# Kernel optimization log

Hardware: AMD Instinct MI355X
Metric: run time of the kernel (lower is better)

Reference implementation:

```python
"""Two layers of a hybrid diffusion / flow-matching backbone over latent tokens with a context prefix.

Inputs:
  x      (BATCH, SEQ, D_MODEL)      noisy latent tokens on a GRID_W-wide latent grid
  c      (BATCH, D_MODEL)           per-sample conditioning (timestep + pooled condition)
  ctx    (BATCH, CTX_LEN, D_MODEL)  context token sequence (no grid, no positions)
  c_ctx  (D_MODEL,)                 learned constant conditioning vector for context tokens
  plus stacked per-layer weights with leading dim DEPTH.
Output:
  (BATCH, SEQ, D_MODEL) latent stream after DEPTH layers.

Each layer: adaLN-modulated pre-RMSNorm -> one combined input projection whose columns are
partitioned among three parallel token mixers (GQA with QK-norm + 2-D axial rotary, MLA with
low-rank KV and decoupled rotary key, FNet-style 2-D Fourier mixing over 4 channel groups) and
three per-branch sigmoid gates -> each branch projected to D_MODEL, gated sum, one output
projection -> adaLN-gated residual; then adaLN-modulated RMSNorm -> SwiGLU FFN -> gated residual.
Context tokens use the same weights, modulated by c_ctx, and only read context tokens; latent
queries attend in one softmax over all context keys plus all latent keys.
"""
import jax, jax.numpy as jnp
from jax import lax

D_MODEL = 1024
BATCH = 8
SEQ = 2048
DEPTH = 2

GRID_W = 64
CTX_LEN = 256
Q_BLOCK = 128
ROPE_THETA = 10000.0
EPS = 1e-6

GQA_HEADS = 8
GQA_KV_HEADS = 2
GQA_GROUP = GQA_HEADS // GQA_KV_HEADS
GQA_HEAD_DIM = 64
GQA_SCALE = GQA_HEAD_DIM ** -0.5
MLA_HEADS = 8
MLA_Q_RANK = 384
MLA_KV_RANK = 256
MLA_NOPE_DIM = 64
MLA_ROPE_DIM = 32
MLA_V_DIM = 64
MLA_SCALE = (MLA_NOPE_DIM + MLA_ROPE_DIM) ** -0.5
MLA_UQ_WIDTH = MLA_HEADS * (MLA_NOPE_DIM + MLA_ROPE_DIM)
MLA_UKV_WIDTH = MLA_HEADS * (MLA_NOPE_DIM + MLA_V_DIM)
FOURIER_GROUPS = 4
FOURIER_GROUP_DIM = 128
FOURIER_WIDTH = FOURIER_GROUPS * FOURIER_GROUP_DIM
N_BRANCH = 3
FFN_HIDDEN = -(-8 * D_MODEL // (3 * 256)) * 256

IN_WIDTHS = (
    GQA_HEADS * GQA_HEAD_DIM,
    GQA_KV_HEADS * GQA_HEAD_DIM,
    GQA_KV_HEADS * GQA_HEAD_DIM,
    MLA_Q_RANK,
    MLA_KV_RANK,
    MLA_ROPE_DIM,
    FOURIER_WIDTH,
    N_BRANCH * D_MODEL,
)
IN_WIDTH = sum(IN_WIDTHS)


def rms_norm(x, g):
    xf = x.astype(jnp.float32)
    y = xf * lax.rsqrt(jnp.mean(xf * xf, axis=-1, keepdims=True) + EPS)
    return (y * g.astype(jnp.float32)).astype(x.dtype)


def modulate(x, g, shift, scale):
    return rms_norm(x, g) * (1 + scale) + shift


def split_in(p):
    idx, acc = [], 0
    for w in IN_WIDTHS[:-1]:
        acc += w
        idx.append(acc)
    return jnp.split(p, idx, axis=-1)


def axial_rope_tables(rows, dim):
    """cos/sin tables (rows*GRID_W, dim): first half of dims encode row, second half column."""
    row_id = jnp.repeat(jnp.arange(rows), GRID_W)
    col_id = jnp.tile(jnp.arange(GRID_W), rows)
    half = dim // 2
    freqs = ROPE_THETA ** (-jnp.arange(0, half, 2, dtype=jnp.float32) / half)

    def axis_angles(pos):
        ang = pos.astype(jnp.float32)[:, None] * freqs[None, :]
        return jnp.concatenate([ang, ang], axis=-1)

    ang = jnp.concatenate([axis_angles(row_id), axis_angles(col_id)], axis=-1)
    return jnp.cos(ang), jnp.sin(ang)


def apply_rope(x, cos, sin):
    """x (B, N, H, dim); rotate-half applied separately within the row half and the column half."""
    dim = x.shape[-1]
    q = dim // 4
    xr = x.reshape(*x.shape[:-1], 2, 2, q)
    rot = jnp.concatenate([-xr[..., 1:2, :], xr[..., 0:1, :]], axis=-2).reshape(x.shape)
    out = x.astype(jnp.float32) * cos[None, :, None, :] + rot.astype(jnp.float32) * sin[None, :, None, :]
    return out.astype(x.dtype)


def attend(q, k, v, scale):
    """Bidirectional softmax attention swept in Q_BLOCK query blocks.
    q (B, N, KV, G, dh), k (B, M, KV, dh), v (B, M, KV, dv) -> (B, N, KV*G*dv)."""
    B, N = q.shape[:2]
    nb = N // Q_BLOCK
    qb = jnp.moveaxis(q.reshape(B, nb, Q_BLOCK, *q.shape[2:]), 1, 0)

    def one_block(qblk):
        s = jnp.einsum('bqkgd,bmkd->bkgqm', qblk, k, preferred_element_type=jnp.float32) * scale
        p = jax.nn.softmax(s, axis=-1).astype(v.dtype)
        return jnp.einsum('bkgqm,bmke->bqkge', p, v)

    o = lax.map(one_block, qb)
    o = jnp.moveaxis(o, 0, 1)
    return o.reshape(B, N, -1)


def gqa_queries(pq, g_q, rope):
    B, N, _ = pq.shape
    q = rms_norm(pq.reshape(B, N, GQA_HEADS, GQA_HEAD_DIM), g_q)
    if rope is not None:
        q = apply_rope(q, *rope)
    return q.reshape(B, N, GQA_KV_HEADS, GQA_GROUP, GQA_HEAD_DIM)


def gqa_keys_values(pk, pv, g_k, rope):
    B, N, _ = pk.shape
    k = rms_norm(pk.reshape(B, N, GQA_KV_HEADS, GQA_HEAD_DIM), g_k)
    if rope is not None:
        k = apply_rope(k, *rope)
    v = pv.reshape(B, N, GQA_KV_HEADS, GQA_HEAD_DIM)
    return k, v


def mla_queries(pcq, g_cq, w_uq, g_qn, g_qr, rope):
    B, N, _ = pcq.shape
    q = (rms_norm(pcq, g_cq) @ w_uq).reshape(B, N, MLA_HEADS, MLA_NOPE_DIM + MLA_ROPE_DIM)
    qn = rms_norm(q[..., :MLA_NOPE_DIM], g_qn)
    qr = rms_norm(q[..., MLA_NOPE_DIM:], g_qr)
    if rope is not None:
        qr = apply_rope(qr, *rope)
    return jnp.concatenate([qn, qr], axis=-1)[:, :, :, None, :]


def mla_keys_values(pckv, pkr, g_ckv, w_ukv, g_kn, g_kr, rope):
    B, N, _ = pckv.shape
    kv = (rms_norm(pckv, g_ckv) @ w_ukv).reshape(B, N, MLA_HEADS, MLA_NOPE_DIM + MLA_V_DIM)
    kn = rms_norm(kv[..., :MLA_NOPE_DIM], g_kn)
    v = kv[..., MLA_NOPE_DIM:]
    kr = rms_norm(pkr, g_kr)[:, :, None, :]
    if rope is not None:
        kr = apply_rope(kr, *rope)
    k = jnp.concatenate([kn, jnp.broadcast_to(kr, (B, N, MLA_HEADS, MLA_ROPE_DIM))], axis=-1)
    return k, v


def fourier_mix(pf):
    """Real part of the orthonormal 2-D DFT over (positions, group channels), per channel group."""
    B, N, _ = pf.shape
    f = pf.astype(jnp.float32).reshape(B, N, FOURIER_GROUPS, FOURIER_GROUP_DIM)
    f = jnp.fft.fft2(f, axes=(1, 3), norm="ortho").real
    return f.reshape(B, N, FOURIER_WIDTH).astype(pf.dtype)


def merge_branches(ya, yb, yc, pg, b_gate, w_br_a, w_br_b, w_br_c, w_out):
    B, N, _ = pg.shape
    g = jax.nn.sigmoid((pg + b_gate).astype(jnp.float32)).astype(ya.dtype)
    g = g.reshape(B, N, N_BRANCH, D_MODEL)
    m = g[:, :, 0] * (ya @ w_br_a) + g[:, :, 1] * (yb @ w_br_b) + g[:, :, 2] * (yc @ w_br_c)
    return m @ w_out


def swiglu(h, w_in, w_out):
    gate, up = jnp.split(h @ w_in, 2, axis=-1)
    return (jax.nn.silu(gate) * up) @ w_out


def setup_inputs(seed: int = 0) -> dict:
    key = jax.random.key(seed)
    ks = jax.random.split(key, 32)
    L, D = DEPTH, D_MODEL
    f32 = jnp.float32

    def w(k, shape, fan_in, gain=1.0):
        return jax.random.normal(k, shape, f32) * (gain * fan_in ** -0.5)

    def gain(k, shape):
        return 1.0 + 0.1 * jax.random.normal(k, shape, f32)

    def bias(k, shape):
        return 0.01 * jax.random.normal(k, shape, f32)

    return {
        "x": jax.random.normal(ks[0], (BATCH, SEQ, D), f32),
        "c": jax.random.normal(ks[1], (BATCH, D), f32),
        "ctx": jax.random.normal(ks[2], (BATCH, CTX_LEN, D), f32),
        "c_ctx": jax.random.normal(ks[3], (D,), f32),
        "w_mod": w(ks[4], (L, D, 6 * D), D, 0.5),
        "b_mod": bias(ks[5], (L, 6 * D)),
        "g_norm1": gain(ks[6], (L, D)),
        "g_norm2": gain(ks[7], (L, D)),
        "w_in": w(ks[8], (L, D, IN_WIDTH), D),
        "g_q_gqa": gain(ks[9], (L, GQA_HEAD_DIM)),
        "g_k_gqa": gain(ks[10], (L, GQA_HEAD_DIM)),
        "g_cq": gain(ks[11], (L, MLA_Q_RANK)),
        "g_ckv": gain(ks[12], (L, MLA_KV_RANK)),
        "w_uq": w(ks[13], (L, MLA_Q_RANK, MLA_UQ_WIDTH), MLA_Q_RANK),
        "w_ukv": w(ks[14], (L, MLA_KV_RANK, MLA_UKV_WIDTH), MLA_KV_RANK),
        "g_q_nope": gain(ks[15], (L, MLA_NOPE_DIM)),
        "g_k_nope": gain(ks[16], (L, MLA_NOPE_DIM)),
        "g_q_rope": gain(ks[17], (L, MLA_ROPE_DIM)),
        "g_k_rope": gain(ks[18], (L, MLA_ROPE_DIM)),
        "b_gate": bias(ks[19], (L, N_BRANCH * D)),
        "w_br_a": w(ks[20], (L, GQA_HEADS * GQA_HEAD_DIM, D), GQA_HEADS * GQA_HEAD_DIM),
        "w_br_b": w(ks[21], (L, MLA_HEADS * MLA_V_DIM, D), MLA_HEADS * MLA_V_DIM),
        "w_br_c": w(ks[22], (L, FOURIER_WIDTH, D), FOURIER_WIDTH),
        "w_out": w(ks[23], (L, D, D), D),
        "w_ffn_in": w(ks[24], (L, D, 2 * FFN_HIDDEN), D),
        "w_ffn_out": w(ks[25], (L, FFN_HIDDEN, D), FFN_HIDDEN),
    }


def reference(x, c, ctx, c_ctx, w_mod, b_mod, g_norm1, g_norm2, w_in, g_q_gqa, g_k_gqa,
              g_cq, g_ckv, w_uq, w_ukv, g_q_nope, g_k_nope, g_q_rope, g_k_rope, b_gate,
              w_br_a, w_br_b, w_br_c, w_out, w_ffn_in, w_ffn_out):
    B, N, D = x.shape
    ROWS = N // GRID_W
    rope_a = axial_rope_tables(ROWS, GQA_HEAD_DIM)
    rope_b = axial_rope_tables(ROWS, MLA_ROPE_DIM)
    silu_c = jax.nn.silu(c)
    silu_cc = jax.nn.silu(c_ctx)
    xc = ctx

    for l in range(DEPTH):
        last = l == DEPTH - 1
        mod = (silu_c @ w_mod[l] + b_mod[l])[:, None, :]
        mod_c = (silu_cc @ w_mod[l] + b_mod[l])[None, None, :]
        sh1, sc1, gt1, sh2, sc2, gt2 = jnp.split(mod, 6, axis=-1)
        csh1, csc1, cgt1, csh2, csc2, cgt2 = jnp.split(mod_c, 6, axis=-1)

        h = modulate(x, g_norm1[l], sh1, sc1)
        hc = modulate(xc, g_norm1[l], csh1, csc1)
        p_q, p_k, p_v, p_cq, p_ckv, p_kr, p_f, p_g = split_in(h @ w_in[l])
        c_q, c_k, c_v, c_cq, c_ckv, c_kr, c_f, c_g = split_in(hc @ w_in[l])

        kc_a, vc_a = gqa_keys_values(c_k, c_v, g_k_gqa[l], None)
        kc_b, vc_b = mla_keys_values(c_ckv, c_kr, g_ckv[l], w_ukv[l], g_k_nope[l], g_k_rope[l], None)

        q_a = gqa_queries(p_q, g_q_gqa[l], rope_a)
        k_a, v_a = gqa_keys_values(p_k, p_v, g_k_gqa[l], rope_a)
        ya = attend(q_a, jnp.concatenate([kc_a, k_a], axis=1),
                    jnp.concatenate([vc_a, v_a], axis=1), GQA_SCALE)
        q_b = mla_queries(p_cq, g_cq[l], w_uq[l], g_q_nope[l], g_q_rope[l], rope_b)
        k_b, v_b = mla_keys_values(p_ckv, p_kr, g_ckv[l], w_ukv[l], g_k_nope[l], g_k_rope[l], rope_b)
        yb = attend(q_b, jnp.concatenate([kc_b, k_b], axis=1),
                    jnp.concatenate([vc_b, v_b], axis=1), MLA_SCALE)
        yc = fourier_mix(p_f)

        x_new = x + gt1 * merge_branches(ya, yb, yc, p_g, b_gate[l], w_br_a[l], w_br_b[l],
                                         w_br_c[l], w_out[l])
        x_new = x_new + gt2 * swiglu(modulate(x_new, g_norm2[l], sh2, sc2), w_ffn_in[l], w_ffn_out[l])

        if not last:
            qc_a = gqa_queries(c_q, g_q_gqa[l], None)
            yca = attend(qc_a, kc_a, vc_a, GQA_SCALE)
            qc_b = mla_queries(c_cq, g_cq[l], w_uq[l], g_q_nope[l], g_q_rope[l], None)
            ycb = attend(qc_b, kc_b, vc_b, MLA_SCALE)
            ycc = fourier_mix(c_f)
            xc = xc + cgt1 * merge_branches(yca, ycb, ycc, c_g, b_gate[l], w_br_a[l], w_br_b[l],
                                            w_br_c[l], w_out[l])
            xc = xc + cgt2 * swiglu(modulate(xc, g_norm2[l], csh2, csc2), w_ffn_in[l], w_ffn_out[l])

        x = x_new

    return x
```

## Files before the change

kernel.hip:

```cpp
#include <hip/hip_runtime.h>
#include <hip/hip_cooperative_groups.h>
#include <cstdint>
#include <cstdio>
namespace cg = cooperative_groups;

#ifndef MK_MULTI
#define MK_MULTI 0
#endif

#define LAS __attribute__((address_space(3)))
typedef unsigned short bf16;
typedef short bf16x8 __attribute__((ext_vector_type(8)));
typedef short s16x4 __attribute__((ext_vector_type(4)));
typedef float f32x2 __attribute__((ext_vector_type(2)));
typedef float f32x4 __attribute__((ext_vector_type(4)));
typedef float f32x16 __attribute__((ext_vector_type(16)));
typedef unsigned u32x2 __attribute__((ext_vector_type(2)));
typedef unsigned u32x4 __attribute__((ext_vector_type(4)));
typedef __bf16 bf16x2_t __attribute__((ext_vector_type(2)));

constexpr int DM = 1024, NB = 8, SEQ = 2048, CTX = 256, NKEY = CTX + SEQ;
constexpr int ML = NB * SEQ, MC = NB * CTX, MT = ML + MC;
constexpr int INW = 5024, NINP = 5120;
constexpr int FFH = 2816;
constexpr float EPS = 1e-6f;
constexpr float LOG2E = 1.4426950408889634f;
constexpr float C2A = 0.125f * LOG2E;
constexpr float C2B = 0.10206207261596577f * LOG2E;
constexpr int NWAVES = 8, NTHR = 512;

constexpr size_t MiB = 1u << 20, KiB = 1024;
constexpr size_t O_CTL = 0;
constexpr size_t O_MOD = 256 * KiB;
constexpr size_t O_ROPEA = 704 * KiB;
constexpr size_t O_ROPEB = 712 * KiB;
constexpr size_t O_STATCQ = 1 * MiB;
constexpr size_t O_STATCKV = O_STATCQ + (size_t)MT * 8 * 4;
constexpr size_t O_DN = 2 * MiB;
constexpr size_t O_DN256 = O_DN + 16 * MiB;
constexpr size_t O_DFTC = O_DN256 + 256 * KiB;
constexpr size_t O_W = O_DN + 16 * MiB + 512 * KiB;
constexpr size_t O_WIN = O_W;
constexpr size_t O_WUQ = O_WIN + (size_t)NINP * 1024 * 2;
constexpr size_t O_WUKV = O_WUQ + 768 * 384 * 2;
constexpr size_t O_WBR = O_WUKV + 1024 * 256 * 2;
constexpr size_t O_WOUT = O_WBR + 1024 * 1536 * 2;
constexpr size_t O_XC = O_W + 16 * MiB + 256 * KiB;
constexpr size_t O_HB = O_XC + 8 * MiB;
constexpr size_t O_PF = O_HB + 36 * MiB;
constexpr size_t O_QA = O_PF + 18 * MiB;
constexpr size_t O_QBN = O_QA + 18 * MiB;
constexpr size_t O_QBR = O_QBN + 18 * MiB;
constexpr size_t O_WFI = O_QA;
constexpr size_t O_WFO = O_WFI + (size_t)5632 * 1024 * 2;
constexpr size_t O_G = O_QBR + 9 * MiB;
constexpr size_t O_CQ = O_G;
constexpr size_t O_CKV = O_CQ + (size_t)MT * 384 * 2;
constexpr size_t O_KA = O_CKV + (size_t)MT * 256 * 2;
constexpr size_t O_VA = O_KA + (size_t)NB * NKEY * 128 * 2;
constexpr size_t O_KB = O_VA + (size_t)NB * NKEY * 128 * 2;
constexpr size_t O_VB = O_KB + (size_t)NB * NKEY * 768 * 2;
constexpr size_t O_ZT1 = O_VB + (size_t)NB * NKEY * 512 * 2;
constexpr size_t O_END = O_ZT1 + 32 * MiB;
static_assert(O_END <= 256 * MiB, "d_ws map exceeds 256 MiB");
static_assert(O_WOUT + 2 * MiB <= O_XC, "W region");
static_assert(O_WFO + (size_t)1024 * 2816 * 2 <= O_G, "ffn weights overlay");
static_assert(O_G + (size_t)MT * 3072 * 2 <= O_END, "gates overlay");
static_assert(O_DFTC + 64 * KiB <= O_W, "dft region");
static_assert(O_STATCKV + (size_t)MT * 4 * 4 <= O_DN, "stats region");

__device__ __forceinline__ unsigned cvtpk(float lo, float hi) { f32x2 v = {lo, hi}; bf16x2_t b = __builtin_convertvector(v, bf16x2_t); return __builtin_bit_cast(unsigned, b); }
__device__ __forceinline__ u32x2 pk4(f32x4 v) { u32x2 r; r.x = cvtpk(v[0], v[1]); r.y = cvtpk(v[2], v[3]); return r; }
__device__ __forceinline__ float bf2f(unsigned short h) { return __uint_as_float((unsigned)h << 16); }
__device__ __forceinline__ f32x4 unpk4(u32x2 w) { f32x4 r; r[0] = __uint_as_float(w.x << 16); r[1] = __uint_as_float(w.x & 0xffff0000u); r[2] = __uint_as_float(w.y << 16); r[3] = __uint_as_float(w.y & 0xffff0000u); return r; }
__device__ __forceinline__ u32x4 pk8(f32x4 a, f32x4 b) { u32x4 r; r.x = cvtpk(a[0], a[1]); r.y = cvtpk(a[2], a[3]); r.z = cvtpk(b[0], b[1]); r.w = cvtpk(b[2], b[3]); return r; }
__device__ __forceinline__ unsigned q8(float g) { return (unsigned)__builtin_rintf(__builtin_fminf(__builtin_fmaxf(g * 255.0f, 1.0f), 255.0f)); }
__device__ __forceinline__ unsigned q8x4(f32x4 g) { return q8(g[0]) | (q8(g[1]) << 8) | (q8(g[2]) << 16) | (q8(g[3]) << 24); }
__device__ __forceinline__ f32x4 uq8x4(unsigned w) { f32x4 r; r[0] = (float)(w & 0xffu); r[1] = (float)((w >> 8) & 0xffu); r[2] = (float)((w >> 16) & 0xffu); r[3] = (float)(w >> 24); return r; }
__device__ __forceinline__ float wave_sum(float v) {
#pragma unroll
    for (int o = 1; o < 64; o <<= 1) v += __shfl_xor(v, o);
    return v;
}
__device__ __forceinline__ float fq_sum(float v) { v += __shfl_xor(v, 16); v += __shfl_xor(v, 32); return v; }
__device__ __forceinline__ float sigmoidf_(float x) { return __builtin_amdgcn_rcpf(1.0f + __expf(-x)); }

namespace pg8 {
constexpr int BM = 256, BK = 64, HALF = 128, HTB = HALF * BK * 2, STAGE_BYTES = 8 * HTB, NXCD = 8, WGM = 8;
__host__ __device__ __forceinline__ int lds_byte(int r, int c) { const int st = (r >> 4) * 2 + (c >> 5), rr = r & 15, cc = c & 31, ob = rr * 64 + cc * 2; return st * 1024 + (ob ^ (((ob >> 9) & 1) << 5)); }
__host__ __device__ __forceinline__ void stage_rc(int b, int& R, int& C) { const int st = b / 1024, sb = b % 1024, swz = sb ^ (((sb >> 9) & 1) << 5); R = (st >> 1) * 16 + swz / 64; C = (st & 1) * 32 + (swz % 64) / 2; }

struct Unit { int pm, pn, kb; const char* A; const char* B; };
struct Gemm { int lda, ldb, K; };

__device__ __forceinline__ void tile_order(int L, int nM, int nN, int& pm, int& pn) {
    const int nwg = nM * nN; int wgid = L;
    { const int q = nwg / NXCD, r = nwg % NXCD, xcd = wgid % NXCD, off = wgid / NXCD; wgid = (xcd < r ? xcd * (q + 1) : r * (q + 1) + (xcd - r) * q) + off; }
    const int nig = WGM * nN, gid = wgid / nig, fm = gid * WGM, gsz = (nM - fm) < WGM ? (nM - fm) : WGM;
    pm = fm + ((wgid % nig) % gsz); pn = (wgid % nig) / gsz;
}

template <class Epi, class Sched>
__device__ __forceinline__ void gemm_phase(LAS unsigned char* lds, const Gemm g, const Sched& S, const Epi& E) {
    int tid = threadIdx.x; asm volatile("" : "+v"(tid));
    const int wid = __builtin_amdgcn_readfirstlane(tid >> 6), lane = tid & 63, wr = wid >> 2, wc = wid & 3, fr = lane & 15, fq = lane >> 4;
    int nt = g.K / BK; asm volatile("" : "+s"(nt));
    unsigned voffA, voffB;
    { int R, C; stage_rc(tid * 16, R, C); voffA = (unsigned)(R * g.lda + C) * 2u; voffB = (unsigned)(R * g.ldb + C) * 2u; }
    const size_t pieceA = (size_t)64 * g.lda * 2, pieceB = (size_t)64 * g.ldb * 2;
    const size_t kstep = (size_t)(BK * 2);
    const size_t hstepA = (size_t)HALF * g.lda * 2, hstepB = (size_t)HALF * g.ldb * 2;
    const unsigned ldsw = (unsigned)wid * 1024u;
    const int aoff = lds_byte(wr * 64 + fr, fq * 8), boff = lds_byte(wc * 32 + fr, fq * 8);
#define PG8_SA(b, h) (((b) * 2 + (h)) * HTB)
#define PG8_SB(b, h) ((4 + (b) * 2 + (h)) * HTB)
#define PG8_STAGE_A(bufoff, gbase) do { _Pragma("unroll") for (int _i = 0; _i < 2; ++_i) \
        __builtin_amdgcn_global_load_lds((const unsigned*)((const char*)(gbase) + _i * pieceA + voffA), (LAS unsigned*)(lds + (bufoff) + ldsw + _i * 8192), 16, 0, 0); } while (0)
#define PG8_STAGE_B(bufoff, gbase) do { _Pragma("unroll") for (int _i = 0; _i < 2; ++_i) \
        __builtin_amdgcn_global_load_lds((const unsigned*)((const char*)(gbase) + _i * pieceB + voffB), (LAS unsigned*)(lds + (bufoff) + ldsw + _i * 8192), 16, 0, 0); } while (0)
#define PG8_LDA(dst, b, h) do { _Pragma("unroll") for (int m = 0; m < 4; ++m) _Pragma("unroll") for (int k = 0; k < 2; ++k) dst[m][k] = *(const LAS bf16x8*)(lds + PG8_SA(b, h) + aoff + m * 2048 + k * 1024); } while (0)
#define PG8_LDB(dst, b, h) do { _Pragma("unroll") for (int n = 0; n < 2; ++n) _Pragma("unroll") for (int k = 0; k < 2; ++k) dst[n][k] = *(const LAS bf16x8*)(lds + PG8_SB(b, h) + boff + n * 2048 + k * 1024); } while (0)
#define PG8_MMA(ai, bj, At, Bt) do { __builtin_amdgcn_s_setprio(1); _Pragma("unroll") for (int m = 0; m < 4; ++m) _Pragma("unroll") for (int n = 0; n < 2; ++n) _Pragma("unroll") for (int k = 0; k < 2; ++k) \
        acc[ai][bj][m][n] = __builtin_amdgcn_mfma_f32_16x16x32_bf16(Bt[n][k], At[m][k], acc[ai][bj][m][n], 0, 0, 0); __builtin_amdgcn_s_setprio(0); } while (0)
#define PG8_WAIT_V(n) asm volatile("s_waitcnt vmcnt(" #n ")" ::: "memory")
#define PG8_WAIT_L(n) asm volatile("s_waitcnt lgkmcnt(" #n ")" ::: "memory")
#define PG8_BAR __builtin_amdgcn_s_barrier()
#define PG8_SCHED __builtin_amdgcn_sched_barrier(0)
    Unit cur, nxt; int ui = 0;
    if (!S.next(0, cur)) return;
    f32x4 acc[2][2][4][2];
#pragma unroll
    for (int a = 0; a < 2; ++a)
#pragma unroll
        for (int b = 0; b < 2; ++b)
#pragma unroll
            for (int m = 0; m < 4; ++m)
#pragma unroll
                for (int n = 0; n < 2; ++n) acc[a][b][m][n] = (f32x4){0.f, 0.f, 0.f, 0.f};
    bf16x8 At[4][2], B0[2][2], B1[2][2];
    const char* cA = cur.A; const char* cB = cur.B;
    PG8_STAGE_B(PG8_SB(0, 0), cB); PG8_STAGE_B(PG8_SB(0, 1), cB + hstepB); PG8_STAGE_A(PG8_SA(0, 0), cA); PG8_STAGE_A(PG8_SA(0, 1), cA + hstepA);
    if (wr == 1) PG8_BAR;
    PG8_WAIT_V(2); PG8_BAR;
    PG8_STAGE_B(PG8_SB(1, 0), cB + kstep); PG8_STAGE_A(PG8_SA(1, 0), cA + kstep); PG8_STAGE_B(PG8_SB(1, 1), cB + hstepB + kstep);
    PG8_WAIT_V(6); PG8_BAR;
    for (;;) {
        const bool has_next = S.next(ui + 1, nxt);
        const char* nA = has_next ? nxt.A : cA; const char* nB = has_next ? nxt.B : cB;
        for (int t = 0; t < nt; t += 2) {
            const bool last = (t == nt - 2);
            const char* a1 = cA + (size_t)(t + 1) * kstep;
            const char* a2 = last ? nA : cA + (size_t)(t + 2) * kstep; const char* b2 = last ? nB : cB + (size_t)(t + 2) * kstep;
            const char* a3 = a2 + kstep; const char* b3 = b2 + kstep;
            PG8_LDB(B0, 0, 0); PG8_LDB(B1, 0, 1); PG8_SCHED; PG8_LDA(At, 0, 0); PG8_STAGE_A(PG8_SA(1, 1), a1 + hstepA);
            PG8_WAIT_V(8); PG8_WAIT_L(0); PG8_BAR; PG8_MMA(0, 0, At, B0); PG8_MMA(0, 1, At, B1); PG8_BAR; PG8_SCHED;
            PG8_LDA(At, 0, 1); PG8_STAGE_B(PG8_SB(0, 0), b2); PG8_STAGE_B(PG8_SB(0, 1), b2 + hstepB); PG8_STAGE_A(PG8_SA(0, 0), a2);
            PG8_WAIT_V(8); PG8_WAIT_L(0); PG8_BAR; PG8_MMA(1, 0, At, B0); PG8_MMA(1, 1, At, B1); PG8_BAR; PG8_SCHED;
            PG8_LDB(B0, 1, 0); PG8_LDB(B1, 1, 1); PG8_SCHED; PG8_LDA(At, 1, 0); PG8_STAGE_A(PG8_SA(0, 1), a2 + hstepA);
            PG8_WAIT_V(8); PG8_WAIT_L(0); PG8_BAR; PG8_MMA(0, 0, At, B0); PG8_MMA(0, 1, At, B1); PG8_BAR; PG8_SCHED;
            PG8_LDA(At, 1, 1); PG8_STAGE_B(PG8_SB(1, 0), b3); PG8_STAGE_B(PG8_SB(1, 1), b3 + hstepB); PG8_STAGE_A(PG8_SA(1, 0), a3);
            PG8_WAIT_V(8); PG8_WAIT_L(0); PG8_BAR; PG8_MMA(1, 0, At, B0); PG8_MMA(1, 1, At, B1); PG8_BAR; PG8_SCHED;
        }
        if (wr == 0) PG8_BAR;
        const bool carry = E(acc, cur, wr, wc, fr, fq);
        if (!has_next) break;
        if (!carry) {
#pragma unroll
            for (int a = 0; a < 2; ++a)
#pragma unroll
                for (int b = 0; b < 2; ++b)
#pragma unroll
                    for (int m = 0; m < 4; ++m)
#pragma unroll
                        for (int n = 0; n < 2; ++n) acc[a][b][m][n] = (f32x4){0.f, 0.f, 0.f, 0.f};
        }
        cur = nxt; cA = nA; cB = nB; ++ui;
        if (wr == 1) PG8_BAR;
    }
    PG8_WAIT_V(0);
    PG8_BAR;
#undef PG8_SA
#undef PG8_SB
#undef PG8_STAGE_A
#undef PG8_STAGE_B
#undef PG8_LDA
#undef PG8_LDB
#undef PG8_MMA
#undef PG8_WAIT_V
#undef PG8_WAIT_L
#undef PG8_BAR
#undef PG8_SCHED
}
}
using pg8::Unit; using pg8::Gemm;

typedef f32x4 Acc[2][2][4][2];

struct RectSched {
    int nM, nN, pm0, G, c, nkb; unsigned long long pnmap;
    const char* A0; size_t dA1, dA2; const char* B; size_t strideAm, strideBn, strideBk;
    __device__ __forceinline__ bool next(int i, Unit& u) const {
        const int ti = i / nkb, kb = i - ti * nkb; const long L = (long)ti * G + c; if (L >= (long)nM * nN) return false;
        int pm, pn; pg8::tile_order((int)L, nM, nN, pm, pn);
        if (pnmap != ~0ull) pn = (int)((pnmap >> (4 * pn)) & 15ull);
        u.pm = pm + pm0; u.pn = pn; u.kb = kb;
        u.A = A0 + (size_t)(kb == 1) * dA1 + (size_t)(kb == 2) * dA2 + (size_t)u.pm * strideAm; u.B = B + (size_t)pn * strideBn + (size_t)kb * strideBk; return true;
    }
};

struct RowInfo { bool ctx; int b; int tok0; };
__device__ __forceinline__ RowInfo row_info(int pm) { RowInfo r; r.ctx = pm >= 64; r.b = r.ctx ? pm - 64 : pm >> 3; r.tok0 = r.ctx ? 0 : (pm & 7) * 256; return r; }

template <bool NORM>
__device__ __forceinline__ void head64(const f32x4 (&a)[2][2], const f32x4 (&g)[2][2], float scale, bool rope, int row_id, int col_id, const float* ropeA, int fq, f32x4 (&o)[2][2]) {
    f32x4 v[2][2];
    if (NORM) {
        float ss = 0.f;
#pragma unroll
        for (int bj = 0; bj < 2; ++bj)
#pragma unroll
            for (int n = 0; n < 2; ++n) { const f32x4 x = a[bj][n]; ss += (x[0] * x[0] + x[1] * x[1]) + (x[2] * x[2] + x[3] * x[3]); }
        ss = fq_sum(ss);
        const float rstd = rsqrtf(ss * (1.0f / 64.0f) + EPS);
#pragma unroll
        for (int bj = 0; bj < 2; ++bj)
#pragma unroll
            for (int n = 0; n < 2; ++n) v[bj][n] = a[bj][n] * rstd * g[bj][n];
    } else {
#pragma unroll
        for (int bj = 0; bj < 2; ++bj)
#pragma unroll
            for (int n = 0; n < 2; ++n) v[bj][n] = a[bj][n];
    }
    if (rope) {
#pragma unroll
        for (int bj = 0; bj < 2; ++bj) {
            const int pos = bj ? col_id : row_id;
            const f32x4 cs = *(const f32x4*)(ropeA + pos * 16 + 4 * fq), sn = *(const f32x4*)(ropeA + 1024 + pos * 16 + 4 * fq);
            o[bj][0] = (v[bj][0] * cs - v[bj][1] * sn) * scale; o[bj][1] = (v[bj][1] * cs + v[bj][0] * sn) * scale;
        }
    } else {
#pragma unroll
        for (int bj = 0; bj < 2; ++bj)
#pragma unroll
            for (int n = 0; n < 2; ++n) o[bj][n] = v[bj][n] * scale;
    }
}
__device__ __forceinline__ void rope32(const f32x4 (&a)[2], const float* g, float scale, bool rope, int row_id, int col_id, const float* ropeB, int fq, f32x4 (&o)[2]) {
    float ss = 0.f;
#pragma unroll
    for (int n = 0; n < 2; ++n) { const f32x4 x = a[n]; ss += (x[0] * x[0] + x[1] * x[1]) + (x[2] * x[2] + x[3] * x[3]); }
    ss = fq_sum(ss);
    const float rstd = rsqrtf(ss * (1.0f / 32.0f) + EPS);
    const int d0 = 16 * (fq >> 1) + 4 * (fq & 1);
    f32x4 v[2];
#pragma unroll
    for (int n = 0; n < 2; ++n) v[n] = a[n] * rstd * *(const f32x4*)(g + d0 + 8 * n);
    if (rope) {
        const int pos = (fq >> 1) ? col_id : row_id;
        const f32x4 cs = *(const f32x4*)(ropeB + pos * 8 + 4 * (fq & 1)), sn = *(const f32x4*)(ropeB + 512 + pos * 8 + 4 * (fq & 1));
        o[0] = (v[0] * cs - v[1] * sn) * scale; o[1] = (v[1] * cs + v[0] * sn) * scale;
    } else { o[0] = v[0] * scale; o[1] = v[1] * scale; }
}

struct EpiIn {
    bf16 *QA, *KA, *VA, *CQ, *CKV, *KB, *PF, *G; float *stat_cq, *stat_ckv;
    const float *gq, *gk, *gkr, *bgate, *ropeA, *ropeB;
    __device__ __forceinline__ bool operator()(Acc& acc, const Unit& u, int wr, int wc, int fr_, int fq_) const {
        int fr = fr_, fq = fq_; asm volatile("" : "+v"(fr), "+v"(fq));
        const RowInfo ri = row_info(u.pm); const bool rope = !ri.ctx;
        const int pn = u.pn;
        if (pn <= 2) {
            const bool isv = (pn == 2 && wc >= 2), isk = (pn == 2 && wc < 2);
            const float* gsrc = (pn < 2) ? gq : gk;
            f32x4 g[2][2];
#pragma unroll
            for (int bj = 0; bj < 2; ++bj)
#pragma unroll
                for (int n = 0; n < 2; ++n) g[bj][n] = *(const f32x4*)(gsrc + 32 * bj + 16 * n + 4 * fq);
#pragma unroll
            for (int ai = 0; ai < 2; ++ai)
#pragma unroll
                for (int m = 0; m < 4; ++m) {
                    const int rt = 128 * ai + 64 * wr + 16 * m + fr;
                    const int row_id = (ri.tok0 + 128 * ai + 64 * wr) >> 6, col_id = 16 * m + fr;
                    f32x4 a[2][2], o[2][2];
#pragma unroll
                    for (int bj = 0; bj < 2; ++bj)
#pragma unroll
                        for (int n = 0; n < 2; ++n) a[bj][n] = acc[ai][bj][m][n];
                    bf16* dst;
                    if (pn < 2) { head64<true>(a, g, C2A, rope, row_id, col_id, ropeA, fq, o); dst = QA + (size_t)(u.pm * 256 + rt) * 512 + (4 * pn + wc) * 64; }
                    else {
                        const size_t key = (size_t)ri.b * NKEY + (ri.ctx ? rt : 256 + ri.tok0 + rt);
                        if (isk) { head64<true>(a, g, 1.0f, rope, row_id, col_id, ropeA, fq, o); dst = KA + key * 128 + wc * 64; }
                        else { head64<false>(a, g, 1.0f, false, 0, 0, ropeA, fq, o); dst = VA + key * 128 + (wc - 2) * 64; }
                    }
#pragma unroll
                    for (int bj = 0; bj < 2; ++bj)
#pragma unroll
                        for (int n = 0; n < 2; ++n) *(u32x2*)(dst + 32 * bj + 16 * n + 4 * fq) = pk4(o[bj][n]);
                }
            (void)isv;
        } else if (pn == 3 || pn == 5) {
            bf16* dstb = (pn == 3) ? CQ : CKV; const int ld = (pn == 3) ? 384 : 256;
            float* st = (pn == 3) ? stat_cq : stat_ckv; const int sld = (pn == 3) ? 8 : 4;
#pragma unroll
            for (int ai = 0; ai < 2; ++ai)
#pragma unroll
                for (int m = 0; m < 4; ++m) {
                    const size_t row = (size_t)u.pm * 256 + 128 * ai + 64 * wr + 16 * m + fr; float ss = 0.f;
#pragma unroll
                    for (int bj = 0; bj < 2; ++bj) { const f32x4 x = acc[ai][bj][m][0], y = acc[ai][bj][m][1];
                        ss += (x[0] * x[0] + x[1] * x[1]) + (x[2] * x[2] + x[3] * x[3]) + (y[0] * y[0] + y[1] * y[1]) + (y[2] * y[2] + y[3] * y[3]);
                        *(u32x4*)(dstb + row * ld + 128 * bj + 32 * wc + 8 * fq) = pk8(x, y); }
                    ss = fq_sum(ss);
                    if (fq == 0) st[row * sld + wc] = ss;
                }
        } else if (pn == 4) {
            f32x4 gk0[2]; (void)gk0;
#pragma unroll
            for (int ai = 0; ai < 2; ++ai)
#pragma unroll
                for (int m = 0; m < 4; ++m) {
                    const int rt = 128 * ai + 64 * wr + 16 * m + fr; const size_t row = (size_t)u.pm * 256 + rt; float ss = 0.f;
                    { const f32x4 x = acc[ai][0][m][0], y = acc[ai][0][m][1];
                      ss += (x[0] * x[0] + x[1] * x[1]) + (x[2] * x[2] + x[3] * x[3]) + (y[0] * y[0] + y[1] * y[1]) + (y[2] * y[2] + y[3] * y[3]);
                      *(u32x4*)(CQ + row * 384 + 256 + 32 * wc + 8 * fq) = pk8(x, y); }
                    ss = fq_sum(ss);
                    if (fq == 0) stat_cq[row * 8 + 4 + wc] = ss;
                    if (wc == 0) {
                        const int row_id = (ri.tok0 + 128 * ai + 64 * wr) >> 6, col_id = 16 * m + fr;
                        f32x4 a[2], o[2]; a[0] = acc[ai][1][m][0]; a[1] = acc[ai][1][m][1];
                        rope32(a, gkr, 1.0f, rope, row_id, col_id, ropeB, fq, o);
                        const size_t key = (size_t)ri.b * NKEY + (ri.ctx ? rt : 256 + ri.tok0 + rt);
                        bf16* dst = KB + key * 768 + 64 + 16 * (fq >> 1) + 4 * (fq & 1);
                        const u32x2 w0 = pk4(o[0]), w1 = pk4(o[1]);
#pragma unroll
                        for (int h = 0; h < 8; ++h) { *(u32x2*)(dst + h * 96) = w0; *(u32x2*)(dst + h * 96 + 8) = w1; }
                    }
                }
        } else if (pn < 8) {
#pragma unroll
            for (int ai = 0; ai < 2; ++ai)
#pragma unroll
                for (int m = 0; m < 4; ++m) {
                    const size_t row = (size_t)u.pm * 256 + 128 * ai + 64 * wr + 16 * m + fr;
#pragma unroll
                    for (int bj = 0; bj < 2; ++bj) *(u32x4*)(PF + row * 512 + (pn - 6) * 256 + 128 * bj + 32 * wc + 8 * fq) = pk8(acc[ai][bj][m][0], acc[ai][bj][m][1]);
                }
        } else {
            const int c0 = (pn - 8) * 256 + 32 * wc + 8 * fq;
            f32x4 bv[2][2];
#pragma unroll
            for (int bj = 0; bj < 2; ++bj)
#pragma unroll
                for (int n = 0; n < 2; ++n) bv[bj][n] = *(const f32x4*)(bgate + c0 + 128 * bj + 4 * n);
            unsigned char* G8 = (unsigned char*)G;
#pragma unroll
            for (int ai = 0; ai < 2; ++ai)
#pragma unroll
                for (int m = 0; m < 4; ++m) {
                    const size_t row = (size_t)u.pm * 256 + 128 * ai + 64 * wr + 16 * m + fr;
#pragma unroll
                    for (int bj = 0; bj < 2; ++bj) { u32x2 w;
#pragma unroll
                        for (int n = 0; n < 2; ++n) { f32x4 x = acc[ai][bj][m][n] + bv[bj][n];
                            x[0] = sigmoidf_(x[0]); x[1] = sigmoidf_(x[1]); x[2] = sigmoidf_(x[2]); x[3] = sigmoidf_(x[3]);
                            if (n == 0) w.x = q8x4(x); else w.y = q8x4(x); }
                        *(u32x2*)(G8 + row * 3072 + c0 + 128 * bj) = w; }
                }
        }
        return false;
    }
};

struct EpiUq {
    bf16 *QBN, *QBR; const float *stat_cq, *gqn, *gqr, *ropeB;
    __device__ __forceinline__ bool operator()(Acc& acc, const Unit& u, int wr, int wc, int fr_, int fq_) const {
        int fr = fr_, fq = fq_; asm volatile("" : "+v"(fr), "+v"(fq));
        const RowInfo ri = row_info(u.pm); const bool rope = !ri.ctx;
        f32x4 g[2][2];
#pragma unroll
        for (int bj = 0; bj < 2; ++bj)
#pragma unroll
            for (int n = 0; n < 2; ++n) g[bj][n] = *(const f32x4*)(gqn + 32 * bj + 16 * n + 4 * fq);
#pragma unroll
        for (int ai = 0; ai < 2; ++ai)
#pragma unroll
            for (int m = 0; m < 4; ++m) {
                const int rt = 128 * ai + 64 * wr + 16 * m + fr; const size_t row = (size_t)u.pm * 256 + rt;
                const f32x4 s0 = *(const f32x4*)(stat_cq + row * 8), s1 = *(const f32x4*)(stat_cq + row * 8 + 4);
                const float rs = rsqrtf(((s0[0] + s0[1]) + (s0[2] + s0[3]) + (s1[0] + s1[1]) + (s1[2] + s1[3])) * (1.0f / 384.0f) + EPS);
                if (u.pn < 2) {
                    f32x4 a[2][2], o[2][2];
#pragma unroll
                    for (int bj = 0; bj < 2; ++bj)
#pragma unroll
                        for (int n = 0; n < 2; ++n) a[bj][n] = acc[ai][bj][m][n] * rs;
                    head64<true>(a, g, C2B, false, 0, 0, ropeB, fq, o);
                    bf16* dst = QBN + row * 512 + (4 * u.pn + wc) * 64;
#pragma unroll
                    for (int bj = 0; bj < 2; ++bj)
#pragma unroll
                        for (int n = 0; n < 2; ++n) *(u32x2*)(dst + 32 * bj + 16 * n + 4 * fq) = pk4(o[bj][n]);
                } else {
                    const int row_id = (ri.tok0 + 128 * ai + 64 * wr) >> 6, col_id = 16 * m + fr;
#pragma unroll
                    for (int bj = 0; bj < 2; ++bj) {
                        f32x4 a[2], o[2]; a[0] = acc[ai][bj][m][0] * rs; a[1] = acc[ai][bj][m][1] * rs;
                        rope32(a, gqr, C2B, rope, row_id, col_id, ropeB, fq, o);
                        bf16* dst = QBR + row * 256 + (4 * bj + wc) * 32 + 16 * (fq >> 1) + 4 * (fq & 1);
                        *(u32x2*)(dst) = pk4(o[0]); *(u32x2*)(dst + 8) = pk4(o[1]);
                    }
                }
            }
        return false;
    }
};

struct EpiUkv {
    bf16 *KB, *VB; const float *stat_ckv, *gkn;
    __device__ __forceinline__ bool operator()(Acc& acc, const Unit& u, int wr, int wc, int fr_, int fq_) const {
        int fr = fr_, fq = fq_; asm volatile("" : "+v"(fr), "+v"(fq));
        const RowInfo ri = row_info(u.pm);
        f32x4 g[2][2];
#pragma unroll
        for (int bj = 0; bj < 2; ++bj)
#pragma unroll
            for (int n = 0; n < 2; ++n) g[bj][n] = *(const f32x4*)(gkn + 32 * bj + 16 * n + 4 * fq);
#pragma unroll
        for (int ai = 0; ai < 2; ++ai)
#pragma unroll
            for (int m = 0; m < 4; ++m) {
                const int rt = 128 * ai + 64 * wr + 16 * m + fr; const size_t row = (size_t)u.pm * 256 + rt;
                const f32x4 s0 = *(const f32x4*)(stat_ckv + row * 4);
                const float rs = rsqrtf(((s0[0] + s0[1]) + (s0[2] + s0[3])) * (1.0f / 256.0f) + EPS);
                const size_t key = (size_t)ri.b * NKEY + (ri.ctx ? rt : 256 + ri.tok0 + rt);
                f32x4 a[2][2], o[2][2];
#pragma unroll
                for (int bj = 0; bj < 2; ++bj)
#pragma unroll
                    for (int n = 0; n < 2; ++n) a[bj][n] = acc[ai][bj][m][n] * rs;
                bf16* dst;
                if (u.pn < 2) { head64<true>(a, g, 1.0f, false, 0, 0, gkn, fq, o); dst = KB + key * 768 + (4 * u.pn + wc) * 96; }
                else { head64<false>(a, g, 1.0f, false, 0, 0, gkn, fq, o); dst = VB + key * 512 + (4 * (u.pn - 2) + wc) * 64; }
#pragma unroll
                for (int bj = 0; bj < 2; ++bj)
#pragma unroll
                    for (int n = 0; n < 2; ++n) *(u32x2*)(dst + 32 * bj + 16 * n + 4 * fq) = pk4(o[bj][n]);
            }
        return false;
    }
};

struct EpiStore {
    bf16* O; int ld;
    __device__ __forceinline__ bool operator()(Acc& acc, const Unit& u, int wr, int wc, int fr_, int fq_) const {
        int fr = fr_, fq = fq_; asm volatile("" : "+v"(fr), "+v"(fq));
#pragma unroll
        for (int ai = 0; ai < 2; ++ai)
#pragma unroll
            for (int m = 0; m < 4; ++m) {
                const size_t row = (size_t)u.pm * 256 + 128 * ai + 64 * wr + 16 * m + fr;
#pragma unroll
                for (int bj = 0; bj < 2; ++bj)
#pragma unroll
                    for (int n = 0; n < 2; ++n) *(u32x2*)(O + row * ld + u.pn * 256 + 128 * bj + 32 * wc + 16 * n + 4 * fq) = pk4(acc[ai][bj][m][n]);
            }
        return false;
    }
};

struct EpiF1 {
    bf16* ZT; int NP;
    __device__ __forceinline__ bool operator()(Acc& acc, const Unit& u, int wr, int wc, int fr_, int fq_) const {
        int fr = fr_, fq = fq_; asm volatile("" : "+v"(fr), "+v"(fq));
        const int b = u.pm >> 2, gch = u.pm & 3;
#pragma unroll
        for (int ai = 0; ai < 2; ++ai)
#pragma unroll
            for (int m = 0; m < 4; ++m) {
                const int ch = gch * 128 + 64 * wr + 16 * m + fr;
                bf16* dst = ZT + ((size_t)b * 512 + ch) * (2 * NP) + ai * NP + u.pn * 256;
#pragma unroll
                for (int bj = 0; bj < 2; ++bj)
#pragma unroll
                    for (int n = 0; n < 2; ++n) *(u32x2*)(dst + 128 * bj + 32 * wc + 16 * n + 4 * fq) = pk4(acc[ai][bj][m][n]);
            }
        return false;
    }
};

struct EpiMerge {
    const unsigned char* G8; bf16* MB;
    __device__ __forceinline__ bool operator()(Acc& acc, const Unit& u, int wr, int wc, int fr_, int fq_) const {
        int fr = fr_, fq = fq_; asm volatile("" : "+v"(fr), "+v"(fq));
        const int kb = u.kb; const int c0 = u.pn * 256 + 32 * wc + 8 * fq;
#pragma unroll
        for (int ai = 0; ai < 2; ++ai)
#pragma unroll
            for (int m = 0; m < 4; ++m) {
                const size_t row = (size_t)u.pm * 256 + 128 * ai + 64 * wr + 16 * m + fr;
                const unsigned char* gp = G8 + row * 3072 + c0;
#pragma unroll
                for (int bj = 0; bj < 2; ++bj) {
                    if (kb < 2) { const u32x2 wa = *(const u32x2*)(gp + kb * 1024 + 128 * bj), wb = *(const u32x2*)(gp + (kb + 1) * 1024 + 128 * bj);
#pragma unroll
                        for (int n = 0; n < 2; ++n) { const f32x4 ga = uq8x4(n ? wa.y : wa.x), gb = uq8x4(n ? wb.y : wb.x);
                            f32x4 r; r[0] = ga[0] * __builtin_amdgcn_rcpf(gb[0]); r[1] = ga[1] * __builtin_amdgcn_rcpf(gb[1]); r[2] = ga[2] * __builtin_amdgcn_rcpf(gb[2]); r[3] = ga[3] * __builtin_amdgcn_rcpf(gb[3]); acc[ai][bj][m][n] *= r; } }
                    else { const u32x2 wc2 = *(const u32x2*)(gp + 2048 + 128 * bj);
                        const f32x4 g0 = uq8x4(wc2.x) * (1.0f / 255.0f), g1 = uq8x4(wc2.y) * (1.0f / 255.0f);
                        *(u32x4*)(MB + row * 1024 + c0 + 128 * bj) = pk8(acc[ai][bj][m][0] * g0, acc[ai][bj][m][1] * g1); }
                }
            }
        return kb < 2;
    }
};

struct EpiRes {
    const float *xin_lat, *xin_ctx; float *xout_lat, *xout_ctx; const float* gate;
    __device__ __forceinline__ bool operator()(Acc& acc, const Unit& u, int wr, int wc, int fr_, int fq_) const {
        int fr = fr_, fq = fq_; asm volatile("" : "+v"(fr), "+v"(fq));
        const RowInfo ri = row_info(u.pm); const int s = ri.ctx ? 8 : ri.b;
        const int c0 = u.pn * 256 + 32 * wc + 4 * fq;
        const float* xin = ri.ctx ? xin_ctx + (size_t)(u.pm - 64) * 256 * 1024 : xin_lat + (size_t)u.pm * 256 * 1024;
        float* xout = ri.ctx ? xout_ctx + (size_t)(u.pm - 64) * 256 * 1024 : xout_lat + (size_t)u.pm * 256 * 1024;
        f32x4 gv[2][2];
#pragma unroll
        for (int bj = 0; bj < 2; ++bj)
#pragma unroll
            for (int n = 0; n < 2; ++n) gv[bj][n] = *(const f32x4*)(gate + s * 6144 + c0 + 128 * bj + 16 * n);
#pragma unroll
        for (int ai = 0; ai < 2; ++ai)
#pragma unroll
            for (int m = 0; m < 4; ++m) {
                const size_t off = (size_t)(128 * ai + 64 * wr + 16 * m + fr) * 1024 + c0;
#pragma unroll
                for (int bj = 0; bj < 2; ++bj)
#pragma unroll
                    for (int n = 0; n < 2; ++n) { const f32x4 xi = *(const f32x4*)(xin + off + 128 * bj + 16 * n); *(f32x4*)(xout + off + 128 * bj + 16 * n) = xi + gv[bj][n] * acc[ai][bj][m][n]; }
                asm volatile("" ::: "memory");
            }
        return false;
    }
};

struct EpiSwiglu {
    bf16* ACT;
    __device__ __forceinline__ bool operator()(Acc& acc, const Unit& u, int wr, int wc, int fr_, int fq_) const {
        int fr = fr_, fq = fq_; asm volatile("" : "+v"(fr), "+v"(fq));
#pragma unroll
        for (int ai = 0; ai < 2; ++ai)
#pragma unroll
            for (int m = 0; m < 4; ++m) {
                const size_t row = (size_t)u.pm * 256 + 128 * ai + 64 * wr + 16 * m + fr;
                f32x4 o[2];
#pragma unroll
                for (int n = 0; n < 2; ++n) { const f32x4 gt = acc[ai][0][m][n], up = acc[ai][1][m][n];
                    o[n][0] = gt[0] * sigmoidf_(gt[0]) * up[0]; o[n][1] = gt[1] * sigmoidf_(gt[1]) * up[1]; o[n][2] = gt[2] * sigmoidf_(gt[2]) * up[2]; o[n][3] = gt[3] * sigmoidf_(gt[3]) * up[3]; }
                *(u32x4*)(ACT + row * FFH + u.pn * 128 + 32 * wc + 8 * fq) = pk8(o[0], o[1]);
            }
        return false;
    }
};

namespace att {
constexpr int KSLOT = 12288, VSLOT = 8192;
constexpr int L_K = 0, L_V = 2 * KSLOT, L_WS = L_V + 2 * VSLOT, L_OST = L_WS + NWAVES * 64 * 4, L_BYTES = L_OST + NWAVES * 4096;
__device__ __forceinline__ int crow(int r, int hi) { return (r & 3) + 8 * (r >> 2) + 4 * hi; }
__device__ __forceinline__ float max3f(float a, float b, float c) { return __builtin_fmaxf(__builtin_fmaxf(a, b), c); }
__device__ __forceinline__ float rowmax(const f32x16& p0, const f32x16& p1) {
    float a = max3f(p0[0], p0[1], p1[0]), b = max3f(p0[2], p0[3], p1[1]); a = max3f(a, p1[2], p1[3]);
#pragma unroll
    for (int r = 4; r < 16; r += 4) { a = max3f(a, p0[r], p0[r + 1]); b = max3f(b, p0[r + 2], p0[r + 3]); a = max3f(a, p1[r], p1[r + 1]); b = max3f(b, p1[r + 2], p1[r + 3]); }
    const float m = __builtin_fmaxf(a, b);
    auto rr = __builtin_amdgcn_permlane32_swap(__float_as_uint(m), __float_as_uint(m), false, false);
    return __builtin_fmaxf(__uint_as_float(rr[0]), __uint_as_float(rr[1]));
}
__device__ __forceinline__ void pv(f32x16* o, int vb, bf16x8 pa0, bf16x8 pa1, bf16x8 pa2, bf16x8 pa3) {
#pragma unroll
    for (int d0 = 0; d0 < 2; ++d0) { s16x4 lo[4], hi[4];
#pragma unroll
        for (int ks = 0; ks < 4; ++ks) {
            asm volatile("ds_read_b64_tr_b16 %0,%1 offset:%c2" : "=&v"(lo[ks]) : "v"(vb), "i"(d0 * 4096 + ks * 1024) : "memory");
            asm volatile("ds_read_b64_tr_b16 %0,%1 offset:%c2" : "=&v"(hi[ks]) : "v"(vb), "i"(d0 * 4096 + ks * 1024 + 512) : "memory"); }
        asm volatile("s_waitcnt lgkmcnt(0)" ::: "memory"); __builtin_amdgcn_sched_barrier(0);
#define PK(k) (bf16x8){lo[k][0], lo[k][1], lo[k][2], lo[k][3], hi[k][0], hi[k][1], hi[k][2], hi[k][3]}
        o[d0] = __builtin_amdgcn_mfma_f32_32x32x16_bf16(pa0, PK(0), o[d0], 0, 0, 0);
        o[d0] = __builtin_amdgcn_mfma_f32_32x32x16_bf16(pa1, PK(1), o[d0], 0, 0, 0);
        o[d0] = __builtin_amdgcn_mfma_f32_32x32x16_bf16(pa2, PK(2), o[d0], 0, 0, 0);
        o[d0] = __builtin_amdgcn_mfma_f32_32x32x16_bf16(pa3, PK(3), o[d0], 0, 0, 0);
#undef PK
    }
}
template <int DQK>
__device__ __forceinline__ void attn_unit(const bf16* Qn, int pqn, const bf16* Qr, int pqr, const bf16* Kh, int pk, const bf16* Vh, int pv_, bf16* O, int po, int NT, LAS unsigned char* shm) {
    constexpr int ND = DQK / 16, NCH = DQK / 8;
    int tid = threadIdx.x; asm volatile("" : "+v"(tid));
    const int lane = tid & 63, r32 = lane & 31, hi = lane >> 5; const int wid = __builtin_amdgcn_readfirstlane(tid >> 6);
    LAS float* wsf = (LAS float*)(shm + L_WS) + wid * 64;
    const bf16* ksrc = Kh + (size_t)lane * pk + wid * 8;
    const bf16* vsrc = Vh + (size_t)(16 * (wid & 3) + (lane >> 2)) * pv_ + (wid >> 2) * 32 + (lane & 3) * 8;
    const int vb0 = (int)(unsigned)(uintptr_t)(shm + L_V) + ((lane >> 4) & 1) * 32 + (lane & 3) * 8 + (4 * hi + ((lane & 15) >> 2)) * 64;
    const LAS unsigned char* kp0 = shm + L_K + hi * 1024 + r32 * 16;
#define DMA_TILE(t, buf) do { \
        __builtin_amdgcn_global_load_lds((const unsigned*)(ksrc + (size_t)(t) * 64 * pk), (LAS unsigned*)(shm + L_K + (buf) * KSLOT + wid * 1024), 16, 0, 0); \
        if (NCH > 8 && wid < NCH - 8) __builtin_amdgcn_global_load_lds((const unsigned*)(ksrc + (size_t)(t) * 64 * pk + 64), (LAS unsigned*)(shm + L_K + (buf) * KSLOT + (wid + 8) * 1024), 16, 0, 0); \
        __builtin_amdgcn_global_load_lds((const unsigned*)(vsrc + (size_t)(t) * 64 * pv_), (LAS unsigned*)(shm + L_V + (buf) * VSLOT + wid * 1024), 16, 0, 0); } while (0)
    DMA_TILE(0, 0);
    bf16x8 qr[ND];
#pragma unroll
    for (int d0 = 0; d0 < 4; ++d0) qr[d0] = *(const bf16x8*)(Qn + (size_t)(wid * 32 + r32) * pqn + d0 * 16 + hi * 8);
    if (ND > 4) {
#pragma unroll
        for (int d0 = 4; d0 < ND; ++d0) qr[d0] = *(const bf16x8*)(Qr + (size_t)(wid * 32 + r32) * pqr + (d0 - 4) * 16 + hi * 8);
    }
    float mrun = -1e30f, l_reg = 0.f; f32x16 o[2]; o[0] = f32x16{}; o[1] = f32x16{};
    for (int t = 0; t < NT; ++t) {
        const int buf = t & 1;
        asm volatile("s_waitcnt vmcnt(0)" ::: "memory");
        __syncthreads();
        if (t + 1 < NT) DMA_TILE(t + 1, buf ^ 1);
        f32x16 p0 = f32x16{}, p1 = f32x16{};
        const LAS unsigned char* kp = kp0 + buf * KSLOT;
#pragma unroll
        for (int d0 = 0; d0 < ND; ++d0) {
            const bf16x8 b0 = *(const LAS bf16x8*)(kp + d0 * 2048), b1 = *(const LAS bf16x8*)(kp + d0 * 2048 + 512);
            p0 = __builtin_amdgcn_mfma_f32_32x32x16_bf16(b0, qr[d0], p0, 0, 0, 0); p1 = __builtin_amdgcn_mfma_f32_32x32x16_bf16(b1, qr[d0], p1, 0, 0, 0);
        }
        const float rm = rowmax(p0, p1);
        if (__any(rm > mrun)) {
            const float mn = __builtin_fmaxf(mrun, rm), al = __builtin_amdgcn_exp2f(mrun - mn); mrun = mn; l_reg *= al;
            if (hi == 0) wsf[r32] = al;
            asm volatile("s_waitcnt lgkmcnt(0)" ::: "memory");
#pragma unroll
            for (int r = 0; r < 16; ++r) { const float f = wsf[crow(r, hi)]; o[0][r] *= f; o[1][r] *= f; }
        }
        float sacc = 0.f;
#pragma unroll
        for (int r = 0; r < 16; ++r) { p0[r] = __builtin_amdgcn_exp2f(p0[r] - mrun); p1[r] = __builtin_amdgcn_exp2f(p1[r] - mrun); sacc += p0[r] + p1[r]; }
        l_reg += sacc;
        u32x4 w0, w1, w2, w3;
        w0 = (u32x4){cvtpk(p0[0], p0[1]), cvtpk(p0[2], p0[3]), cvtpk(p0[4], p0[5]), cvtpk(p0[6], p0[7])};
        w1 = (u32x4){cvtpk(p0[8], p0[9]), cvtpk(p0[10], p0[11]), cvtpk(p0[12], p0[13]), cvtpk(p0[14], p0[15])};
        w2 = (u32x4){cvtpk(p1[0], p1[1]), cvtpk(p1[2], p1[3]), cvtpk(p1[4], p1[5]), cvtpk(p1[6], p1[7])};
        w3 = (u32x4){cvtpk(p1[8], p1[9]), cvtpk(p1[10], p1[11]), cvtpk(p1[12], p1[13]), cvtpk(p1[14], p1[15])};
        pv(o, vb0 + buf * VSLOT, __builtin_bit_cast(bf16x8, w0), __builtin_bit_cast(bf16x8, w1), __builtin_bit_cast(bf16x8, w2), __builtin_bit_cast(bf16x8, w3));
    }
#undef DMA_TILE
    { auto rr = __builtin_amdgcn_permlane32_swap(__float_as_uint(l_reg), __float_as_uint(l_reg), false, false); l_reg = __uint_as_float(rr[0]) + __uint_as_float(rr[1]); }
    if (hi == 0) wsf[32 + r32] = l_reg;
    asm volatile("s_waitcnt lgkmcnt(0)" ::: "memory");
    float rli[16];
#pragma unroll
    for (int r = 0; r < 16; ++r) rli[r] = __builtin_amdgcn_rcpf(wsf[32 + crow(r, hi)]);
    LAS bf16* stg = (LAS bf16*)(shm + L_OST) + wid * 2048;
#pragma unroll
    for (int r = 0; r < 16; ++r) { const int orow = crow(r, hi);
#pragma unroll
        for (int d0 = 0; d0 < 2; ++d0) stg[orow * 64 + d0 * 32 + r32] = (bf16)(cvtpk(o[d0][r] * rli[r], 0.f) & 0xffffu); }
    asm volatile("s_waitcnt lgkmcnt(0)" ::: "memory");
    bf16* Ow = O + (size_t)(wid * 32) * po;
#pragma unroll
    for (int i = 0; i < 4; ++i) { const int row = i * 8 + (lane >> 3), ch = lane & 7; const u32x4 v = *(const LAS u32x4*)(stg + row * 64 + ch * 8); *(u32x4*)(Ow + (size_t)row * po + ch * 8) = v; }
    asm volatile("s_waitcnt lgkmcnt(0)" ::: "memory");
    __syncthreads();
}
}


namespace attq {
using att::crow;
constexpr int NSLOT = 3;
#define SBAR() __builtin_amdgcn_sched_barrier(0)
__device__ __forceinline__ void glds16(const void* gsrc, unsigned lds_dst) { unsigned keep;
    asm volatile("s_mov_b32 %0, m0\n\ts_mov_b32 m0, %2\n\ts_nop 0\n\tglobal_load_lds_dwordx4 %1, off\n\ts_mov_b32 m0, %0" : "=&s"(keep) : "v"(gsrc), "s"(lds_dst) : "memory"); }
__device__ __forceinline__ float max3f(float a, float b, float c) { float r; asm("v_max3_f32 %0, %1, %2, %3" : "=v"(r) : "v"(a), "v"(b), "v"(c)); return r; }
__device__ __forceinline__ float max2f(float a, float b) { float r; asm("v_max_f32_e32 %0, %1, %2" : "=v"(r) : "v"(a), "v"(b)); return r; }
__device__ __forceinline__ float fadd_s(float a, float b) { float r; asm("v_add_f32_e32 %0, %1, %2" : "=v"(r) : "v"(a), "v"(b)); return r; }
__device__ __forceinline__ float fsub_s(float a, float b) { float r; asm("v_sub_f32_e32 %0, %1, %2" : "=v"(r) : "v"(a), "v"(b)); return r; }
template <int N> __device__ __forceinline__ void wait_bar() { asm volatile("s_waitcnt vmcnt(%0) lgkmcnt(0)\n\ts_barrier" :: "n"(N) : "memory"); }
#define WAIT_BAR(N) wait_bar<(N)>()
template <int ND> __device__ __forceinline__ void qkt(f32x16& p0, f32x16& p1, const char* Kslot, const bf16x8* qr, const f32x16& negm, int r32, int hi) {
    const char* kb = Kslot + hi * 1024 + r32 * 16;
#pragma unroll
    for (int d0 = 0; d0 < ND; ++d0) {
        const bf16x8 b0 = *reinterpret_cast<const bf16x8*>(kb + d0 * 2048);
        const bf16x8 b1 = *reinterpret_cast<const bf16x8*>(kb + d0 * 2048 + 512);
        if (d0 == 0) { p0 = __builtin_amdgcn_mfma_f32_32x32x16_bf16(b0, qr[0], negm, 0, 0, 0); p1 = __builtin_amdgcn_mfma_f32_32x32x16_bf16(b1, qr[0], negm, 0, 0, 0); }
        else { p0 = __builtin_amdgcn_mfma_f32_32x32x16_bf16(b0, qr[d0], p0, 0, 0, 0); p1 = __builtin_amdgcn_mfma_f32_32x32x16_bf16(b1, qr[d0], p1, 0, 0, 0); } }
}
typedef __attribute__((address_space(3))) const char* lds_cptr;
typedef short v4i16_t __attribute__((ext_vector_type(4)));
template <int ND> __device__ __forceinline__ void kloadall(bf16x8* kf, lds_cptr kp) {
    kf[0] = *(const LAS bf16x8*)(kp);        kf[1] = *(const LAS bf16x8*)(kp + 512);
    kf[2] = *(const LAS bf16x8*)(kp + 2048); kf[3] = *(const LAS bf16x8*)(kp + 2560);
    kf[4] = *(const LAS bf16x8*)(kp + 4096); kf[5] = *(const LAS bf16x8*)(kp + 4608);
    kf[6] = *(const LAS bf16x8*)(kp + 6144); kf[7] = *(const LAS bf16x8*)(kp + 6656);
    if constexpr (ND == 6) { kf[8] = *(const LAS bf16x8*)(kp + 8192); kf[9] = *(const LAS bf16x8*)(kp + 8704); kf[10] = *(const LAS bf16x8*)(kp + 10240); kf[11] = *(const LAS bf16x8*)(kp + 10752); }
}
__device__ __forceinline__ void kload2(bf16x8* kf, lds_cptr kp, int j) { kf[2 * j] = *(const LAS bf16x8*)(kp + j * 2048); kf[2 * j + 1] = *(const LAS bf16x8*)(kp + j * 2048 + 512); }
__device__ __forceinline__ s16x4 vtr(lds_cptr p) { return __builtin_bit_cast(s16x4, __builtin_amdgcn_ds_read_tr16_b64_v4i16((LAS v4i16_t*)p)); }
__device__ __forceinline__ float rowmax(const f32x16& p0, const f32x16& p1) {
    float a = max3f(p0[0], p0[1], p1[0]), b = max3f(p0[2], p0[3], p1[1]); a = max3f(a, p1[2], p1[3]);
#pragma unroll
    for (int r = 4; r < 16; r += 4) { a = max3f(a, p0[r], p0[r + 1]); b = max3f(b, p0[r + 2], p0[r + 3]); a = max3f(a, p1[r], p1[r + 1]); b = max3f(b, p1[r + 2], p1[r + 3]); }
    const float m = max2f(a, b);
    auto rr = __builtin_amdgcn_permlane32_swap(__float_as_uint(m), __float_as_uint(m), false, false);
    return max2f(__uint_as_float(rr[0]), __uint_as_float(rr[1]));
}
template <int ND, int THRL>
__device__ __forceinline__ void attn_unit(const bf16* Q, int pq, const bf16* Qr, int pqr, const bf16* __restrict__ Kh, int pk, const bf16* __restrict__ Vh, int pkv, bf16* O, int po, int NT, char* shm) {
    constexpr int SLOTB = (ND == 6) ? 12288 : 8192, KD = (ND == 6) ? 2 : 1;
    constexpr int LDS_K = 0, LDS_V = NSLOT * SLOTB, LDS_WS = 2 * NSLOT * SLOTB, LDS_OST = LDS_WS + NWAVES * 64 * 4;
    int tid = threadIdx.x; asm volatile("" : "+v"(tid));
    const int lane = tid & 63, r32 = lane & 31, hi = lane >> 5; const int wid = __builtin_amdgcn_readfirstlane(tid >> 6);
    const bf16* Qw = Q + (size_t)(wid * 32) * pq;
    const unsigned lds0 = (unsigned)(uintptr_t)shm;
    float* wsf = (float*)(shm + LDS_WS) + wid * 64;
    const bf16* ksrc = Kh + (size_t)lane * pk + wid * 8;
    const bf16* ksrc2 = Kh + (size_t)lane * pk + (8 + (wid & 3)) * 8;
    const unsigned kdst2 = lds0 + LDS_K + (8 + (wid & 3)) * 1024; (void)ksrc2; (void)kdst2;
    const bf16* vsrc = Vh + (size_t)(16 * (wid & 3) + (lane >> 2)) * pkv + (wid >> 2) * 32 + (lane & 3) * 8;
    const unsigned kdst = lds0 + LDS_K + wid * 1024, vdst = lds0 + LDS_V + wid * 1024;
#define DMA_K(t, slot) do { glds16(ksrc + (size_t)(t) * 64 * pk, (unsigned)__builtin_amdgcn_readfirstlane(kdst + (slot))); if constexpr (ND == 6) glds16(ksrc2 + (size_t)(t) * 64 * pk, (unsigned)__builtin_amdgcn_readfirstlane(kdst2 + (slot))); } while (0)
#define DMA_V(t, slot) glds16(vsrc + (size_t)(t) * 64 * pkv, (unsigned)__builtin_amdgcn_readfirstlane(vdst + (slot)))
    const int vb0 = (int)(lds0 + LDS_V) + ((lane >> 4) & 1) * 32 + (lane & 3) * 8 + (4 * hi + ((lane & 15) >> 2)) * 64;
    const char* Kbase = shm + LDS_K; bf16x8 kf[2 * ND];
    const lds_cptr shm3 = (lds_cptr)shm; const lds_cptr kp0 = shm3 + LDS_K + hi * 1024 + r32 * 16; const lds_cptr vp0 = shm3 + LDS_V + ((lane >> 4) & 1) * 32 + (lane & 3) * 8 + (4 * hi + ((lane & 15) >> 2)) * 64;
    DMA_K(0, 0); DMA_V(0, 0); DMA_K(1, SLOTB);
    bf16x8 qr[ND];
#pragma unroll
    for (int d0 = 0; d0 < 4; ++d0) qr[d0] = *reinterpret_cast<const bf16x8*>(&Qw[(size_t)r32 * pq + d0 * 16 + hi * 8]);
    if constexpr (ND == 6) {
#pragma unroll
        for (int d0 = 4; d0 < 6; ++d0) qr[d0] = *reinterpret_cast<const bf16x8*>(&Qr[(size_t)(wid * 32 + r32) * pqr + (d0 - 4) * 16 + hi * 8]); }
    float mhat = 0.f, l_reg = 0.f; f32x16 o[2]; o[0] = f32x16{}; o[1] = f32x16{}; f32x16 negm = f32x16{}; asm volatile("" : "+v"(negm));
    bool resc = false;
#define START(P0, P1) do { const float rm = rowmax(P0, P1); resc = false; \
    { const float dl = rm; mhat = fadd_s(mhat, dl); \
      _Pragma("unroll") for (int r = 0; r < 16; ++r) { P0[r] = fsub_s(P0[r], dl); P1[r] = fsub_s(P1[r], dl); } \
      _Pragma("unroll") for (int r = 0; r < 16; ++r) negm[r] = -mhat; asm volatile("" : "+v"(negm)); } \
    _Pragma("unroll") for (int r = 0; r < 16; ++r) P0[r] = __builtin_amdgcn_exp2f(P0[r]); } while (0)
#define RESC() do { if (resc) { asm volatile("s_waitcnt lgkmcnt(0)" ::: "memory"); \
      _Pragma("unroll") for (int d_ = 0; d_ < 2; ++d_) _Pragma("unroll") for (int r = 0; r < 16; ++r) o[d_][r] *= wsf[crow(r, hi)]; } } while (0)
    f32x16 pA0, pA1, pB0, pB1;
    int sl_prev = 0, sl_cur = 0, sl_next = SLOTB;
#define ROT() do { sl_prev = sl_cur; sl_cur = sl_next; sl_next = (sl_next == (NSLOT - 1) * SLOTB) ? 0 : sl_next + SLOTB; } while (0)
    DMA_K(2, 2 * SLOTB);
    WAIT_BAR(1 + 2 * KD);
    qkt<ND>(pA0, pA1, Kbase, qr, negm, r32, hi); asm volatile("s_nop 15\n\ts_nop 7" : "+v"(pA0), "+v"(pA1));
    START(pA0, pA1);
    _Pragma("unroll") for (int r = 0; r < 16; ++r) pA1[r] = __builtin_amdgcn_exp2f(pA1[r]);
    WAIT_BAR(0);
    DMA_K(3, 0); DMA_V(1, SLOTB);
    ROT();
    kloadall<ND>(kf, kp0 + sl_cur);
    WAIT_BAR(KD + 1);
    s16x4 vlo[8], vhi[8]; u32x4 pw0, pw1, pw2, pw3;
#define PKW(P, B) cvtpk(P[B], P[B + 1])
#define PAF(k) __builtin_bit_cast(bf16x8, pw##k)
#define VFR(i) (bf16x8){vlo[i][0], vlo[i][1], vlo[i][2], vlo[i][3], vhi[i][0], vhi[i][1], vhi[i][2], vhi[i][3]}
#define PIN(x) asm volatile("" : "+v"(x))
#define MX3(a, b, c) __builtin_fmaxf(__builtin_fmaxf((a), (b)), (c))
#define GAPA(MF, A0, A1, A2, A3, W0, W1, PW) do { MF; sacc += A0; sacc += A1; sacc += A2; sacc += A3; PIN(sacc); W0; W1; PIN(PW); SBAR(); } while (0)
#define EX(v) __builtin_amdgcn_exp2f(v)
#define GAPB(MF, X, B) do { MF; X[B] = EX(X[B]); X[B + 1] = EX(X[B + 1]); X[B + 2] = EX(X[B + 2]); X[B + 3] = EX(X[B + 3]); PIN(X); SBAR(); } while (0)
#define VRD(i) do { vlo[i] = vtr(vp_ + (((i) >> 2) * 4096 + ((i) & 3) * 1024)); vhi[i] = vtr(vp_ + (((i) >> 2) * 4096 + ((i) & 3) * 1024 + 512)); } while (0)
#define KRD(G, j) do { if (G) { kload2(kf, kp0 + sl_next, j); SBAR(); } } while (0)
#define STEP(C0, C1, P0, P1, t, GK, GV, GL) do { SBAR(); \
    const lds_cptr vp_ = vp0 + sl_prev; \
    VRD(0); SBAR(); float sacc = (P0[0] + P0[1]); \
    GAPA(C0 = __builtin_amdgcn_mfma_f32_32x32x16_bf16(kf[0], qr[0], negm, 0, 0, 0), P0[2], P0[3], P0[4], P0[5],     pw0[0] = PKW(P0, 0), pw0[1] = PKW(P0, 2), pw0); \
    VRD(4); SBAR(); GAPA(C1 = __builtin_amdgcn_mfma_f32_32x32x16_bf16(kf[1], qr[0], negm, 0, 0, 0), P0[6], P0[7], P0[8], P0[9],     pw0[2] = PKW(P0, 4), pw0[3] = PKW(P0, 6), pw0); \
    VRD(1); SBAR(); GAPA(C0 = __builtin_amdgcn_mfma_f32_32x32x16_bf16(kf[2], qr[1], C0, 0, 0, 0),   P0[10], P0[11], P0[12], P0[13], pw1[0] = PKW(P0, 8), pw1[1] = PKW(P0, 10), pw1); \
    VRD(5); SBAR(); GAPA(C1 = __builtin_amdgcn_mfma_f32_32x32x16_bf16(kf[3], qr[1], C1, 0, 0, 0),   P0[14], P0[15], P1[0], P1[1],   pw1[2] = PKW(P0, 12), pw1[3] = PKW(P0, 14), pw1); \
    VRD(2); SBAR(); GAPA(C0 = __builtin_amdgcn_mfma_f32_32x32x16_bf16(kf[4], qr[2], C0, 0, 0, 0),   P1[2], P1[3], P1[4], P1[5],     pw2[0] = PKW(P1, 0), pw2[1] = PKW(P1, 2), pw2); \
    VRD(6); SBAR(); GAPA(C1 = __builtin_amdgcn_mfma_f32_32x32x16_bf16(kf[5], qr[2], C1, 0, 0, 0),   P1[6], P1[7], P1[8], P1[9],     pw2[2] = PKW(P1, 4), pw2[3] = PKW(P1, 6), pw2); \
    VRD(3); SBAR(); GAPA(C0 = __builtin_amdgcn_mfma_f32_32x32x16_bf16(kf[6], qr[3], C0, 0, 0, 0),   P1[10], P1[11], P1[12], P1[13], pw3[0] = PKW(P1, 8), pw3[1] = PKW(P1, 10), pw3); \
    VRD(7); SBAR(); GAPA(C1 = __builtin_amdgcn_mfma_f32_32x32x16_bf16(kf[7], qr[3], C1, 0, 0, 0),   P1[14], P1[15], 0.f, 0.f,       pw3[2] = PKW(P1, 12), pw3[3] = PKW(P1, 14), pw3); \
    if constexpr (ND == 6) { C0 = __builtin_amdgcn_mfma_f32_32x32x16_bf16(kf[8], qr[4], C0, 0, 0, 0); SBAR(); C1 = __builtin_amdgcn_mfma_f32_32x32x16_bf16(kf[9], qr[4], C1, 0, 0, 0); SBAR(); \
      C0 = __builtin_amdgcn_mfma_f32_32x32x16_bf16(kf[10], qr[5], C0, 0, 0, 0); SBAR(); C1 = __builtin_amdgcn_mfma_f32_32x32x16_bf16(kf[11], qr[5], C1, 0, 0, 0); SBAR(); } \
    l_reg += sacc; \
    if (GK) { DMA_K((t) + 3, sl_cur); } if (GV) { DMA_V((t) + 1, sl_next); } \
    { float a = MX3(C0[0], C0[1], C1[0]), b = MX3(C0[2], C0[3], C1[1]); a = MX3(a, C1[2], C1[3]); \
      _Pragma("unroll") for (int r = 4; r < 16; r += 4) { a = MX3(a, C0[r], C0[r + 1]); b = MX3(b, C0[r + 2], C0[r + 3]); a = MX3(a, C1[r], C1[r + 1]); b = MX3(b, C1[r + 2], C1[r + 3]); } \
      float rm = __builtin_fmaxf(a, b); { auto rr = __builtin_amdgcn_permlane32_swap(__float_as_uint(rm), __float_as_uint(rm), false, false); rm = __builtin_fmaxf(__uint_as_float(rr[0]), __uint_as_float(rr[1])); } \
      resc = false; \
      if (__builtin_expect(__any(rm > (float)THRL), 0)) { const float dl = __builtin_fmaxf(rm, 0.f); mhat += dl; \
        _Pragma("unroll") for (int r = 0; r < 16; ++r) { C0[r] -= dl; C1[r] -= dl; } \
        _Pragma("unroll") for (int r = 0; r < 16; ++r) negm[r] = -mhat; asm volatile("" : "+v"(negm)); \
        const float f = __builtin_amdgcn_exp2f(-dl); l_reg *= f; if (hi == 0) wsf[r32] = f; resc = true; } } \
    SBAR(); \
    GAPB(o[0] = __builtin_amdgcn_mfma_f32_32x32x16_bf16(PAF(0), VFR(0), o[0], 0, 0, 0), C0, 0); \
    GAPB(o[1] = __builtin_amdgcn_mfma_f32_32x32x16_bf16(PAF(0), VFR(4), o[1], 0, 0, 0), C0, 4); \
    KRD(GL, 0); GAPB(o[0] = __builtin_amdgcn_mfma_f32_32x32x16_bf16(PAF(1), VFR(1), o[0], 0, 0, 0), C0, 8); \
    KRD(GL, 1); GAPB(o[1] = __builtin_amdgcn_mfma_f32_32x32x16_bf16(PAF(1), VFR(5), o[1], 0, 0, 0), C0, 12); \
    KRD(GL, 2); GAPB(o[0] = __builtin_amdgcn_mfma_f32_32x32x16_bf16(PAF(2), VFR(2), o[0], 0, 0, 0), C1, 0); \
    KRD(GL, 3); GAPB(o[1] = __builtin_amdgcn_mfma_f32_32x32x16_bf16(PAF(2), VFR(6), o[1], 0, 0, 0), C1, 4); \
    if constexpr (ND == 6) { KRD(GL, 4); } GAPB(o[0] = __builtin_amdgcn_mfma_f32_32x32x16_bf16(PAF(3), VFR(3), o[0], 0, 0, 0), C1, 8); \
    if constexpr (ND == 6) { KRD(GL, 5); } GAPB(o[1] = __builtin_amdgcn_mfma_f32_32x32x16_bf16(PAF(3), VFR(7), o[1], 0, 0, 0), C1, 12); \
    } while (0)
    int t = 1;
    for (; t + 5 < NT; t += 2) {
        STEP(pB0, pB1, pA0, pA1, t, true, true, true);     WAIT_BAR(KD + 1); RESC(); ROT();
        STEP(pA0, pA1, pB0, pB1, t + 1, true, true, true); WAIT_BAR(KD + 1); RESC(); ROT();
    }
#define ENDW(tt) do { if ((tt) + 3 < NT) { WAIT_BAR(KD + 1); } else if ((tt) + 2 < NT) { WAIT_BAR(1); } else { WAIT_BAR(0); } } while (0)
    for (; t + 1 < NT; t += 2) {
        STEP(pB0, pB1, pA0, pA1, t, (t + 3 < NT), (t + 1 < NT), (t + 1 < NT));     ENDW(t);     RESC(); ROT();
        STEP(pA0, pA1, pB0, pB1, t + 1, (t + 4 < NT), (t + 2 < NT), (t + 2 < NT)); ENDW(t + 1); RESC(); ROT();
    }
    STEP(pB0, pB1, pA0, pA1, NT - 1, false, false, false); RESC();
    { float sacc = pB0[0] + pB0[1]; _Pragma("unroll") for (int r = 2; r < 16; ++r) sacc += pB0[r]; _Pragma("unroll") for (int r = 0; r < 16; ++r) sacc += pB1[r]; l_reg += sacc;
      pw0 = (u32x4){PKW(pB0, 0), PKW(pB0, 2), PKW(pB0, 4), PKW(pB0, 6)}; pw1 = (u32x4){PKW(pB0, 8), PKW(pB0, 10), PKW(pB0, 12), PKW(pB0, 14)}; pw2 = (u32x4){PKW(pB1, 0), PKW(pB1, 2), PKW(pB1, 4), PKW(pB1, 6)}; pw3 = (u32x4){PKW(pB1, 8), PKW(pB1, 10), PKW(pB1, 12), PKW(pB1, 14)};
      SBAR(); att::pv(o, vb0 + sl_cur, PAF(0), PAF(1), PAF(2), PAF(3)); }
#undef PKW
#undef PAF
#undef VFR
#undef PIN
#undef MX3
#undef GAPA
#undef GAPB
#undef EX
#undef VRD
#undef KRD
#undef STEP
#undef ENDW
    { auto rr = __builtin_amdgcn_permlane32_swap(__float_as_uint(l_reg), __float_as_uint(l_reg), false, false); l_reg = __uint_as_float(rr[0]) + __uint_as_float(rr[1]); }
    if (hi == 0) wsf[32 + r32] = l_reg; asm volatile("s_waitcnt lgkmcnt(0)" ::: "memory");
    float rli[16];
#pragma unroll
    for (int r = 0; r < 16; ++r) rli[r] = __builtin_amdgcn_rcpf(wsf[32 + crow(r, hi)]);
    bf16* Ow = O + (size_t)(wid * 32) * po;
    { bf16* stg = (bf16*)(shm + LDS_OST) + wid * 2048;
#pragma unroll
      for (int r = 0; r < 16; ++r) { const int orow = crow(r, hi);
#pragma unroll
        for (int d0 = 0; d0 < 2; ++d0) stg[orow * 64 + d0 * 32 + r32] = (bf16)(cvtpk(o[d0][r] * rli[r], 0.f) & 0xffffu); }
      asm volatile("s_waitcnt lgkmcnt(0)" ::: "memory");
#pragma unroll
      for (int i = 0; i < 4; ++i) { const int row = i * 8 + (lane >> 3), ch = lane & 7; const u32x4 v = *(const u32x4*)(stg + row * 64 + ch * 8); *(u32x4*)(Ow + (size_t)row * po + ch * 8) = v; } }
    asm volatile("s_waitcnt lgkmcnt(0)\n\ts_barrier" ::: "memory");
#undef DMA_K
#undef DMA_V
#undef START
#undef RESC
#undef ROT
}
#undef SBAR
#undef WAIT_BAR
}

#define RLX_AGENT __ATOMIC_RELAXED, __HIP_MEMORY_SCOPE_AGENT
#define XB_TMO      128
#define XB_XCNT(j)  (256  + 64 * (j))
#define XB_XSUB(j)  (1280 + 64 * (j))
#define XB_XGEN(j)  (2304 + 64 * (j))
#define XB_TOP      3328
#define XB_TOPGEN   3392
#define XCD_BAR_WORDS 3456
#define XB_SPIN_CAP (1u << 18)
__device__ __forceinline__ unsigned xb_ld(unsigned* p)              { return __hip_atomic_load(p, __ATOMIC_RELAXED, __HIP_MEMORY_SCOPE_AGENT); }
__device__ __forceinline__ unsigned xb_add(unsigned* p, unsigned v) { return __hip_atomic_fetch_add(p, v, __ATOMIC_RELAXED, __HIP_MEMORY_SCOPE_AGENT); }
__device__ __forceinline__ unsigned xb_xcc_id() { return (unsigned)__builtin_amdgcn_s_getreg((3 << 11) | 20) & 0xFu; }
#define XB_SPIN(cond, bar) do { unsigned _sp = 0; while (cond) { __builtin_amdgcn_s_sleep(1); \
    if ((++_sp & 255u) == 0u) { if (xb_ld(&(bar)[XB_TMO])) break; if (_sp > XB_SPIN_CAP) { atomicAdd(&(bar)[XB_TMO], 1u); break; } } } } while (0)
struct XcdBarrier { unsigned* bar; unsigned x; volatile LAS unsigned* st; };
__device__ __forceinline__ XcdBarrier xcd_barrier_post(unsigned* bar, volatile LAS unsigned* st) {
    XcdBarrier b; b.bar = bar; b.x = xb_xcc_id(); b.st = st;
    if (threadIdx.x == 0) (void)xb_add(&bar[XB_XCNT(b.x)], 1u);
    return b;
}
__device__ __forceinline__ void xcd_barrier_complete(unsigned* bar, unsigned x, unsigned& nloc, unsigned& nx) {
    const unsigned G = gridDim.x * gridDim.y * gridDim.z;
    unsigned sum, cnt, mine, sp = 0u;
    for (;;) {
        sum = 0u; cnt = 0u; mine = 0u;
#pragma unroll
        for (unsigned j = 0; j < 16; ++j) { const unsigned c = xb_ld(&bar[XB_XCNT(j)]); sum += c; cnt += (c > 0u) ? 1u : 0u; mine = (j == x) ? c : mine; }
        if (sum == G) break;
        __builtin_amdgcn_s_sleep(1);
        if ((++sp & 255u) == 0u) { if (xb_ld(&bar[XB_TMO])) break; if (sp > XB_SPIN_CAP) { atomicAdd(&bar[XB_TMO], 1u); break; } }
    }
    nloc = mine > 0u ? mine : 1u; nx = cnt > 0u ? cnt : 1u;
}
__device__ __forceinline__ void xcd_barrier(const XcdBarrier& b) {
    asm volatile("s_waitcnt vmcnt(0)" ::: "memory");
    __syncthreads();
    if (threadIdx.x == 0) {
        unsigned* bar = b.bar;
        __builtin_amdgcn_s_waitcnt(0);
        unsigned nloc = b.st[0], nx = b.st[1];
        if (nloc == 0u) { xcd_barrier_complete(bar, b.x, nloc, nx); b.st[0] = nloc; b.st[1] = nx; }
        const unsigned old = xb_add(&bar[XB_XSUB(b.x)], 1u);
        const unsigned gen = old / nloc;
        if (old + 1u == (gen + 1u) * nloc) {
            __builtin_amdgcn_fence(__ATOMIC_RELEASE, "agent");
            asm volatile("s_waitcnt vmcnt(0)" ::: "memory");
            const unsigned og = xb_add(&bar[XB_TOP], 1u);
            const unsigned tg = og / nx;
            if (og + 1u == (tg + 1u) * nx) xb_add(&bar[XB_TOPGEN], 1u);
            else XB_SPIN(xb_ld(&bar[XB_TOPGEN]) == tg, bar);
            __builtin_amdgcn_fence(__ATOMIC_ACQUIRE, "agent");
            xb_add(&bar[XB_XGEN(b.x)], 1u);
            asm volatile("s_waitcnt vmcnt(0)" ::: "memory");
        } else {
            XB_SPIN(xb_ld(&bar[XB_XGEN(b.x)]) == gen, bar);
            __builtin_amdgcn_fence(__ATOMIC_ACQUIRE, "agent");
            asm volatile("s_waitcnt vmcnt(0)" ::: "memory");
        }
    }
    __syncthreads();
}
constexpr int LDS_MISC = 131072 + 1024;
constexpr size_t CTL_ZERO_BYTES = 64 * KiB;

struct Args { const float* in[26]; float* out; unsigned char* ws; int ph_lo, ph_hi; };
constexpr int LDS_BYTES = 147456;
constexpr int NPHASE = 21;

typedef const __attribute__((address_space(4))) unsigned char* KP;
__device__ __forceinline__ const float* kin(KP kp, int k) { return *(const float* const __attribute__((address_space(4)))*)(kp + 8 * k); }
__device__ __forceinline__ float* kout(KP kp) { return *(float* const __attribute__((address_space(4)))*)(kp + 208); }
__device__ __forceinline__ unsigned char* kws(KP kp) { return *(unsigned char* const __attribute__((address_space(4)))*)(kp + 216); }
static_assert(sizeof(Args) == 232, "Args layout");
struct Ctx {
    LAS unsigned char* lds; int tid, lane, wave, vcu, G; unsigned char* ws; int cv_rank, cv_n;
};

enum MatId { M_WIN = 0, M_WUQ, M_WUKV, M_NAT, M_FFI, M_NATP };
__device__ __forceinline__ int rope_perm(int p) { const int n = p >> 4, fq = (p >> 2) & 3, j = p & 3; return 16 * (fq >> 1) + 8 * n + 4 * (fq & 1) + j; }
__device__ __forceinline__ int head_perm(int pc, int& wc) { wc = (pc >> 5) & 3; return 32 * (pc >> 7) + (pc & 31); }
__device__ __forceinline__ int pg32(int x) { const int p = x & 31; return (x & ~31) | (8 * ((p >> 2) & 3) + 4 * (p >> 4) + (p & 3)); }
__device__ __forceinline__ int src_col(int mat, int n) {
    const int t = n >> 8, pc = n & 255; int wc;
    switch (mat) {
    case M_WIN:
        if (t < 2) { const int d = head_perm(pc, wc); return (4 * t + wc) * 64 + d; }
        if (t == 2) { const int d = head_perm(pc, wc); return wc < 2 ? 512 + wc * 64 + d : 640 + (wc - 2) * 64 + d; }
        if (t == 3) return 768 + pg32(pc);
        if (t == 4) { if (pc < 128) return 768 + 256 + pg32(pc); if (pc < 160) return 1408 + rope_perm(pc - 128); return -1; }
        if (t == 5) return 1152 + pg32(pc);
        if (t < 8) return 1440 + (t - 6) * 256 + pg32(pc);
        return 1952 + (t - 8) * 256 + pg32(pc);
    case M_WUQ:
        if (t < 2) { const int d = head_perm(pc, wc); return (4 * t + wc) * 96 + d; }
        { const int bj = pc >> 7, w2 = (pc >> 5) & 3; return (4 * bj + w2) * 96 + 64 + rope_perm(pc & 31); }
    case M_WUKV:
        { const int d = head_perm(pc, wc); return t < 2 ? (4 * t + wc) * 128 + d : (4 * (t - 2) + wc) * 128 + 64 + d; }
    case M_FFI:
        return pc < 128 ? t * 128 + pg32(pc) : FFH + t * 128 + pg32(pc - 128);
    case M_NATP: return pg32(n);
    default: return n;
    }
}
__device__ __forceinline__ void xpose_item(const float* W, int ldw, const float* kscale, bf16* WT, int ldo, int kcol0, int mat, int nblk, int item, LAS float* scr, int lane) {
    const int kb = item / nblk, nb = item % nblk, k0 = 64 * kb, n0 = 32 * nb;
    const int sc = src_col(mat, n0 + (lane & 31));
#pragma unroll 8
    for (int i = 0; i < 32; ++i) { const int kk = 2 * i + (lane >> 5); float v = 0.f; if (sc >= 0) { v = W[(size_t)(k0 + kk) * ldw + sc]; if (kscale) v *= kscale[k0 + kk]; } scr[kk * 33 + (lane & 31)] = v; }
    asm volatile("s_waitcnt lgkmcnt(0)" ::: "memory");
    const int c = lane & 7;
#pragma unroll
    for (int j = 0; j < 4; ++j) { const int n = (lane >> 3) + 8 * j; const LAS float* s = scr + (8 * c) * 33 + n;
        u32x4 o; o.x = cvtpk(s[0 * 33], s[1 * 33]); o.y = cvtpk(s[2 * 33], s[3 * 33]); o.z = cvtpk(s[4 * 33], s[5 * 33]); o.w = cvtpk(s[6 * 33], s[7 * 33]);
        *(u32x4*)(WT + (size_t)(n0 + n) * ldo + kcol0 + k0 + 8 * c) = o; }
    asm volatile("s_waitcnt lgkmcnt(0)" ::: "memory");
}
__device__ __forceinline__ void run_xjob(const Ctx& F, int& base, const float* W, int ldw, const float* kscale, bf16* WT, int ldo, int kcol0, int mat, int K, int N) {
    LAS float* scr = (LAS float*)(F.lds + F.wave * 16384);
    const int gw = F.cv_rank * NWAVES + F.wave, NGW = F.cv_n * NWAVES;
    const int nblk = N / 32, nit = (K / 64) * nblk;
    int first = gw - (base % NGW); if (first < 0) first += NGW;
    for (int it = first; it < nit; it += NGW) xpose_item(W, ldw, kscale, WT, ldo, kcol0, mat, nblk, it, scr, F.lane);
    base += nit;
}

__device__ __forceinline__ void norm_pass(const Ctx& F, const float* x_lat, const float* x_ctx, bf16* HB, const float* gnorm, const float* mod_l, int shift_off, int nrows) {
    const int gw = F.vcu * NWAVES + F.wave, NGW = F.G * NWAVES;
    const int per = (nrows + NGW - 1) / NGW; const int r0 = gw * per, r1 = min(nrows, r0 + per);
    int cur_s = -1; f32x4 ca[4], cb[4];
    for (int r = r0; r < r1; ++r) {
        const bool ctx = r >= ML; const int s = ctx ? 8 : r >> 11;
        if (s != cur_s) { cur_s = s; const float* sh = mod_l + s * 6144 + shift_off; const float* scl = sh + 1024;
#pragma unroll
            for (int j = 0; j < 4; ++j) { const f32x4 g = *(const f32x4*)(gnorm + 256 * j + 4 * F.lane); const f32x4 sc1 = *(const f32x4*)(scl + 256 * j + 4 * F.lane); ca[j] = g * (sc1 + 1.0f); cb[j] = *(const f32x4*)(sh + 256 * j + 4 * F.lane); } }
        const float* xr = ctx ? x_ctx + (size_t)(r - ML) * 1024 : x_lat + (size_t)r * 1024;
        f32x4 v[4]; float ss = 0.f;
#pragma unroll
        for (int j = 0; j < 4; ++j) { v[j] = *(const f32x4*)(xr + 256 * j + 4 * F.lane); ss += (v[j][0] * v[j][0] + v[j][1] * v[j][1]) + (v[j][2] * v[j][2] + v[j][3] * v[j][3]); }
        const float rstd = rsqrtf(wave_sum(ss) * (1.0f / 1024.0f) + EPS);
#pragma unroll
        for (int j = 0; j < 4; ++j) *(u32x2*)(HB + (size_t)r * 1024 + 256 * j + 4 * F.lane) = pk4(v[j] * rstd * ca[j] + cb[j]);
    }
}

__device__ __forceinline__ void mod_items(const Ctx& F, KP kp) {
    const float* c = kin(kp, 1); const float* cc = kin(kp, 3); const float* wmod = kin(kp, 4); const float* bmod = kin(kp, 5);
    float* mod = (float*)(F.ws + O_MOD);
    LAS float* sl = (LAS float*)F.lds;
    LAS float* red = sl + 9 * 1024;
    for (int it = F.vcu; it < 192; it += F.G) {
        const int l = it / 96, n0 = (it % 96) * 64;
        __syncthreads();
        for (int i = F.tid; i < 9 * 1024; i += NTHR) { const float v = (i < 8192) ? c[i] : cc[i - 8192]; sl[i] = v * sigmoidf_(v); }
        __syncthreads();
        float acc[9];
#pragma unroll
        for (int s = 0; s < 9; ++s) acc[s] = 0.f;
        const float* wp = wmod + (size_t)l * 1024 * 6144 + n0 + F.lane;
        for (int k = F.wave * 128; k < F.wave * 128 + 128; ++k) { const float w = wp[(size_t)k * 6144];
#pragma unroll
            for (int s = 0; s < 9; ++s) acc[s] += sl[s * 1024 + k] * w; }
#pragma unroll
        for (int s = 0; s < 9; ++s) red[(F.wave * 9 + s) * 64 + F.lane] = acc[s];
        __syncthreads();
        for (int i = F.tid; i < 9 * 64; i += NTHR) { float t = 0.f;
#pragma unroll
            for (int w = 0; w < 8; ++w) t += red[w * 576 + i];
            const int s = i / 64, n = n0 + (i & 63); mod[(l * 9 + s) * 6144 + n] = t + bmod[l * 6144 + n]; }
    }
    __syncthreads();
}
__device__ __forceinline__ void table_items(const Ctx& F) {
    const int gt = (F.vcu * NTHR) + F.tid, NT_ = F.G * NTHR;
    float* ra = (float*)(F.ws + O_ROPEA); float* rb = (float*)(F.ws + O_ROPEB);
    for (int i = gt; i < 1024; i += NT_) { const int pos = i >> 4, f = i & 15; const float fr = powf(10000.0f, -(float)(2 * f) / 32.0f); const float ang = (float)pos * fr; ra[i] = cosf(ang); ra[1024 + i] = sinf(ang); }
    for (int i = gt; i < 512; i += NT_) { const int pos = i >> 3, f = i & 7; const float fr = powf(10000.0f, -(float)(2 * f) / 16.0f); const float ang = (float)pos * fr; rb[i] = cosf(ang); rb[512 + i] = sinf(ang); }
    bf16* DN = (bf16*)(F.ws + O_DN); bf16* DN2 = (bf16*)(F.ws + O_DN256); bf16* DC = (bf16*)(F.ws + O_DFTC);
    { const float sc = 0.022097086912079608f;
      for (int i = gt; i < 2048 * 2048 / 2; i += NT_) { const int n = i >> 10, k = (i & 1023) * 2; float s0, c0, s1, c1;
          sincospif((float)((n * k) & 2047) * (1.0f / 1024.0f), &s0, &c0); sincospif((float)((n * (k + 1)) & 2047) * (1.0f / 1024.0f), &s1, &c1);
          *(unsigned*)(DN + (size_t)n * 4096 + k) = cvtpk(c0 * sc, c1 * sc); *(unsigned*)(DN + (size_t)n * 4096 + 2048 + k) = cvtpk(-s0 * sc, -s1 * sc); } }
    { const float sc = 0.0625f;
      for (int i = gt; i < 256 * 256; i += NT_) { const int n = i >> 8, k = i & 255; float s0, c0; sincospif((float)((n * k) & 255) * (1.0f / 128.0f), &s0, &c0);
          DN2[n * 512 + k] = (bf16)(cvtpk(c0 * sc, 0.f) & 0xffff); DN2[n * 512 + 256 + k] = (bf16)(cvtpk(-s0 * sc, 0.f) & 0xffff); } }
    { const float sc = 0.08838834764831845f;
      for (int i = gt; i < 256 * 128; i += NT_) { const int r = i >> 7, k = i & 127; float s0, c0; sincospif((float)(((r & 127) * k) & 127) * (1.0f / 64.0f), &s0, &c0);
          DC[i] = (bf16)(cvtpk((r < 128 ? c0 : s0) * sc, 0.f) & 0xffff); } }
}
__device__ __forceinline__ void convert_weights_main(const Ctx& F, KP kp, int l) {
    int base = 0;
    run_xjob(F, base, kin(kp, 8) + (size_t)l * 1024 * INW, INW, nullptr, (bf16*)(F.ws + O_WIN), 1024, 0, M_WIN, 1024, NINP);
    run_xjob(F, base, kin(kp, 13) + (size_t)l * 384 * 768, 768, kin(kp, 11) + l * 384, (bf16*)(F.ws + O_WUQ), 384, 0, M_WUQ, 384, 768);
    run_xjob(F, base, kin(kp, 14) + (size_t)l * 256 * 1024, 1024, kin(kp, 12) + l * 256, (bf16*)(F.ws + O_WUKV), 256, 0, M_WUKV, 256, 1024);
    run_xjob(F, base, kin(kp, 20) + (size_t)l * 512 * 1024, 1024, nullptr, (bf16*)(F.ws + O_WBR), 1536, 0, M_NATP, 512, 1024);
    run_xjob(F, base, kin(kp, 21) + (size_t)l * 512 * 1024, 1024, nullptr, (bf16*)(F.ws + O_WBR), 1536, 512, M_NATP, 512, 1024);
    run_xjob(F, base, kin(kp, 22) + (size_t)l * 512 * 1024, 1024, nullptr, (bf16*)(F.ws + O_WBR), 1536, 1024, M_NATP, 512, 1024);
    run_xjob(F, base, kin(kp, 23) + (size_t)l * 1024 * 1024, 1024, nullptr, (bf16*)(F.ws + O_WOUT), 1024, 0, M_NAT, 1024, 1024);
}
__device__ __forceinline__ void convert_weights_ffn(const Ctx& F, KP kp, int l) {
    int base = 0;
    run_xjob(F, base, kin(kp, 24) + (size_t)l * 1024 * 2 * FFH, 2 * FFH, nullptr, (bf16*)(F.ws + O_WFI), 1024, 0, M_FFI, 1024, 2 * FFH);
    run_xjob(F, base, kin(kp, 25) + (size_t)l * FFH * 1024, 1024, nullptr, (bf16*)(F.ws + O_WFO), FFH, 0, M_NAT, FFH, 1024);
}

struct F1Sched {
    int nb_tok, G, c, row0, rows_per_b, nunits; const char* A; const char* PF;
    __device__ __forceinline__ bool next(int i, Unit& u) const {
        const long L = (long)i * G + c; if (L >= nunits) return false;
        const int j = (int)L % nb_tok, bg = (int)L / nb_tok, gch = bg & 3, b = bg >> 2;
        u.pm = b * 4 + gch; u.pn = j; u.kb = 0; u.A = A; u.B = PF + ((size_t)(row0 + b * rows_per_b + j * 256) * 512 + gch * 128) * 2; return true;
    }
};
struct F2Sched {
    int nM, G, c, row0, rows_per_b, nunits; const char* DN; const char* ZT; size_t K2;
    __device__ __forceinline__ bool next(int i, Unit& u) const {
        const long L = (long)i * G + c; if (L >= nunits) return false;
        const int pn = (int)L & 1, r = (int)L >> 1, pm = r % nM, b = r / nM;
        u.pm = (row0 + b * rows_per_b) / 256 + pm; u.pn = pn; u.kb = 0;
        u.A = DN + (size_t)pm * 256 * K2 * 2; u.B = ZT + ((size_t)b * 512 + pn * 256) * K2 * 2; return true;
    }
};

#ifndef DIAG_SUB
#define DIAG_SUB -1
#endif
#ifndef TIME_REP
#define TIME_REP 0
#endif
#define REP(b) ((TIME_REP & (b)) ? 2 : 1)
#define SUB_ON(k) (DIAG_SUB < 0 || DIAG_SUB == (k))
#ifndef DIAG_PART
#define DIAG_PART 0xffff
#endif
#define PART_ON(b) ((DIAG_PART & (b)) != 0)
__global__ void __launch_bounds__(NTHR, 2) fwd_kernel(Args args) {
    extern __shared__ __attribute__((aligned(16))) unsigned char lds_raw[];
    const int c = (int)blockIdx.x, G = (int)gridDim.x;
#if !MK_MULTI
    cg::grid_group grid = cg::this_grid();
    if (threadIdx.x < 2) ((volatile LAS unsigned*)((LAS unsigned char*)lds_raw + LDS_MISC))[threadIdx.x] = 0u;
    __syncthreads();
    const XcdBarrier xbar = xcd_barrier_post((unsigned*)(*(unsigned char* const __attribute__((address_space(4)))*)((KP)__builtin_amdgcn_kernarg_segment_ptr() + 216) + O_CTL) + 1024, (volatile LAS unsigned*)((LAS unsigned char*)lds_raw + LDS_MISC));
#define GRID_SYNC(first) do { if (first) grid.sync(); else xcd_barrier(xbar); } while (0)
#else
#define GRID_SYNC(first) do {} while (0)
#endif
    for (int ph = args.ph_lo; ph < args.ph_hi; ++ph) {
        KP kp = (KP)__builtin_amdgcn_kernarg_segment_ptr(); asm volatile("" : "+s"(kp));
        int tid_ = threadIdx.x; asm volatile("" : "+v"(tid_));
        Ctx F; F.lds = (LAS unsigned char*)lds_raw; F.tid = tid_; F.lane = tid_ & 63; F.wave = __builtin_amdgcn_readfirstlane(tid_ >> 6);
        F.G = G; F.vcu = (G % 8 == 0) ? (c % 8) * (G / 8) + c / 8 : c; F.cv_rank = F.vcu; F.cv_n = G;
        unsigned char* ws = kws(kp); F.ws = ws; float* const outp = kout(kp);
        const float* mod = (const float*)(ws + O_MOD);
        const float* ropeA = (const float*)(ws + O_ROPEA); const float* ropeB = (const float*)(ws + O_ROPEB);
        float* stat_cq = (float*)(ws + O_STATCQ); float* stat_ckv = (float*)(ws + O_STATCKV);
        bf16* HB = (bf16*)(ws + O_HB); bf16* PF = (bf16*)(ws + O_PF); bf16* QA = (bf16*)(ws + O_QA); bf16* QBN = (bf16*)(ws + O_QBN); bf16* QBR = (bf16*)(ws + O_QBR);
        bf16* CQ = (bf16*)(ws + O_CQ); bf16* CKV = (bf16*)(ws + O_CKV); bf16* KA = (bf16*)(ws + O_KA); bf16* VA = (bf16*)(ws + O_VA); bf16* KB = (bf16*)(ws + O_KB); bf16* VB = (bf16*)(ws + O_VB);
        bf16* GT = (bf16*)(ws + O_G); bf16* ACT = (bf16*)(ws + O_G); bf16* MB = HB; bf16* YC = PF;
        float* XC = (float*)(ws + O_XC);
        if (ph == 0) { if (SUB_ON(10))
            for (int rep_ = 0; rep_ < REP(1); ++rep_) { mod_items(F, kp); table_items(F); convert_weights_main(F, kp, 0); }
        } else {
            const int l = (ph - 1) / 10, sub = (ph - 1) % 10;
            const bool L1 = (l == 1);
            const int nMt = L1 ? 64 : 72;
            const float* xin_lat = L1 ? outp : kin(kp, 0); const float* xin_ctx = L1 ? XC : kin(kp, 2);
            const float* mod_l = mod + (size_t)l * 9 * 6144;
            bf16* ZT = L1 ? (bf16*)(ws + O_ZT1) : (bf16*)outp; bf16* ZTC = (bf16*)outp + (size_t)8 * 512 * 4096;
            switch (sub) {
            case 0: if (SUB_ON(0)) {
                if (L1 && G != 256) convert_weights_main(F, kp, 1);
                for (int rep_ = 0; rep_ < REP(2); ++rep_) norm_pass(F, xin_lat, xin_ctx, HB, kin(kp, 6) + l * 1024, mod_l, 0, MT);
            } break;
            case 1: if (SUB_ON(1)) {
                EpiIn E{QA, KA, VA, CQ, CKV, KB, PF, GT, stat_cq, stat_ckv, kin(kp, 9) + l * 64, kin(kp, 10) + l * 64, kin(kp, 18) + l * 32, kin(kp, 19) + l * 3072, ropeA, ropeB};
                const Gemm g{1024, 1024, 1024};
                RectSched S{L1 ? 64 : 72, 8, 0, G, c, 1, ~0ull, (const char*)HB, 0, 0, (const char*)(ws + O_WIN), (size_t)256 * 1024 * 2, (size_t)256 * 1024 * 2, 0};
                pg8::gemm_phase(F.lds, g, S, E);
                if (L1) { RectSched S2{8, 3, 64, G, c, 1, 0x542ull, (const char*)HB, 0, 0, (const char*)(ws + O_WIN), (size_t)256 * 1024 * 2, (size_t)256 * 1024 * 2, 0};
                    pg8::gemm_phase(F.lds, g, S2, E); }
            } break;
            case 2: if (SUB_ON(2)) {
                for (int rep_ = 0; rep_ < REP(4); ++rep_) { EpiUq E{QBN, QBR, stat_cq, kin(kp, 15) + l * 64, kin(kp, 17) + l * 32, ropeB}; const Gemm g{384, 384, 384};
                  RectSched S{L1 ? 64 : 72, 3, 0, G, c, 1, ~0ull, (const char*)CQ, 0, 0, (const char*)(ws + O_WUQ), (size_t)256 * 384 * 2, (size_t)256 * 384 * 2, 0};
                  pg8::gemm_phase(F.lds, g, S, E); }
                for (int rep_ = 0; rep_ < REP(8); ++rep_) { EpiUkv E{KB, VB, stat_ckv, kin(kp, 16) + l * 64}; const Gemm g{256, 256, 256};
                  RectSched S{72, 4, 0, G, c, 1, ~0ull, (const char*)CKV, 0, 0, (const char*)(ws + O_WUKV), (size_t)256 * 256 * 2, (size_t)256 * 256 * 2, 0};
                  pg8::gemm_phase(F.lds, g, S, E); }
                for (int rep_ = 0; rep_ < REP(16); ++rep_) { EpiF1 E{ZT, 2048}; const Gemm g{128, 512, 128};
                  F1Sched S{8, G, c, 0, 2048, 256, (const char*)(ws + O_DFTC), (const char*)PF};
                  pg8::gemm_phase(F.lds, g, S, E); }
                if (!L1) { EpiF1 E{ZTC, 256}; const Gemm g{128, 512, 128};
                  F1Sched S{1, G, c, ML, 256, 32, (const char*)(ws + O_DFTC), (const char*)PF};
                  pg8::gemm_phase(F.lds, g, S, E); }
            } break;
            case 3: if (SUB_ON(3)) {
                LAS unsigned char* shm = F.lds;
                if (TIME_REP & 32) for (int i = 0;; ++i) {
                    const int L = i * G + c; if (L >= 512) break; const int qb = L & 7, h = (L >> 3) & 7, b = L >> 6;
                    const size_t row0 = (size_t)b * SEQ + qb * 256; const size_t key0 = (size_t)b * NKEY;
                    attq::attn_unit<4, 8>(QA + row0 * 512 + h * 64, 512, nullptr, 0, KA + key0 * 128 + (h >> 2) * 64, 128, VA + key0 * 128 + (h >> 2) * 64, 128, CQ + row0 * 512 + h * 64, 512, NKEY / 64, (char*)lds_raw);
                }
                if (TIME_REP & 64) for (int i = 0;; ++i) {
                    const int L = i * G + c; if (L >= 512) break; const int qb = L & 7, h = (L >> 3) & 7, b = L >> 6;
                    const size_t row0 = (size_t)b * SEQ + qb * 256; const size_t key0 = (size_t)b * NKEY;
                    attq::attn_unit<6, 8>(QBN + row0 * 512 + h * 64, 512, QBR + row0 * 256 + h * 32, 256, KB + key0 * 768 + h * 96, 768, VB + key0 * 512 + h * 64, 512, CQ + row0 * 512 + h * 64, 512, NKEY / 64, (char*)lds_raw);
                }
                for (int i = 0;; ++i) {
                    int L; if (G == 256) { if (c < 128) { if (i >= 3) break; L = c + 128 * i; } else { if (i >= 1) break; L = 384 + (c - 128); } } else { L = i * G + c; if (L >= 512) break; }
                    const int qb = L & 7, h = (L >> 3) & 7, b = L >> 6;
                    const size_t row0 = (size_t)b * SEQ + qb * 256; const size_t key0 = (size_t)b * NKEY;
                    attq::attn_unit<4, 8>(QA + row0 * 512 + h * 64, 512, nullptr, 0, KA + key0 * 128 + (h >> 2) * 64, 128, VA + key0 * 128 + (h >> 2) * 64, 128, QA + row0 * 512 + h * 64, 512, NKEY / 64, (char*)lds_raw);
                }
                for (int i = 0;; ++i) {
                    const int L = i * G + c; if (L >= 512) break; const int qb = L & 7, h = (L >> 3) & 7, b = L >> 6;
                    const size_t row0 = (size_t)b * SEQ + qb * 256; const size_t key0 = (size_t)b * NKEY;
                    attq::attn_unit<6, 8>(QBN + row0 * 512 + h * 64, 512, QBR + row0 * 256 + h * 32, 256, KB + key0 * 768 + h * 96, 768, VB + key0 * 512 + h * 64, 512, QBN + row0 * 512 + h * 64, 512, NKEY / 64, (char*)lds_raw);
                }
                if (!L1) {
                    for (int i = 0;; ++i) {
                        const int L = i * G + ((c + 128) % G); if (L >= 128) break; const int h = L & 7, b = (L >> 3) & 7; const bool mla = L >= 64;
                        const size_t row0 = (size_t)ML + b * CTX; const size_t key0 = (size_t)b * NKEY;
                        if (!mla) attq::attn_unit<4, 8>(QA + row0 * 512 + h * 64, 512, nullptr, 0, KA + key0 * 128 + (h >> 2) * 64, 128, VA + key0 * 128 + (h >> 2) * 64, 128, QA + row0 * 512 + h * 64, 512, CTX / 64, (char*)lds_raw);
                        else attq::attn_unit<6, 8>(QBN + row0 * 512 + h * 64, 512, QBR + row0 * 256 + h * 32, 256, KB + key0 * 768 + h * 96, 768, VB + key0 * 512 + h * 64, 512, QBN + row0 * 512 + h * 64, 512, CTX / 64, (char*)lds_raw);
                    }
                }
                for (int rep_ = 0; rep_ < REP(128); ++rep_) { EpiStore E{YC, 512}; const Gemm g{4096, 4096, 4096};
                  F2Sched S{8, G, (c + 128) % G, 0, 2048, 128, (const char*)(ws + O_DN), (const char*)ZT, 4096};
                  pg8::gemm_phase(F.lds, g, S, E); }
                if (!L1) { EpiStore E{YC, 512}; const Gemm g{512, 512, 512};
                  F2Sched S{1, G, c, ML, 256, 16, (const char*)(ws + O_DN256), (const char*)ZTC, 512};
                  pg8::gemm_phase(F.lds, g, S, E); }
            } break;
            case 4: if (SUB_ON(4)) {
                EpiIn E{QA, KA, VA, CQ, CKV, KB, PF, GT, stat_cq, stat_ckv, kin(kp, 9) + l * 64, kin(kp, 10) + l * 64, kin(kp, 18) + l * 32, kin(kp, 19) + l * 3072, ropeA, ropeB};
                const Gemm g{1024, 1024, 1024};
                RectSched S{nMt, 12, 0, G, c, 1, ~0ull, (const char*)HB, 0, 0, (const char*)(ws + O_WIN) + (size_t)8 * 256 * 1024 * 2, (size_t)256 * 1024 * 2, (size_t)256 * 1024 * 2, 0};
                struct PnShift { RectSched s; __device__ __forceinline__ bool next(int i, Unit& u) const { if (!s.next(i, u)) return false; u.pn += 8; return true; } } S8{S};
                for (int rep_ = 0; rep_ < REP(256); ++rep_) pg8::gemm_phase(F.lds, g, S8, E);
            } break;
            case 5: if (SUB_ON(5)) {
                for (int rep_ = 0; rep_ < REP(512); ++rep_) { EpiMerge E{(const unsigned char*)GT, MB}; const Gemm g{512, 1536, 512};
                RectSched S{nMt, 4, 0, G, c, 3, ~0ull, (const char*)QA, (size_t)((const char*)QBN - (const char*)QA), (size_t)((const char*)YC - (const char*)QA), (const char*)(ws + O_WBR), (size_t)256 * 512 * 2, (size_t)256 * 1536 * 2, (size_t)512 * 2};
                pg8::gemm_phase(F.lds, g, S, E); }
            } break;
            case 6: if (SUB_ON(6)) {
                EpiRes E{xin_lat, xin_ctx, outp, XC, mod_l + 2048}; const Gemm g{1024, 1024, 1024};
                RectSched S{nMt, 4, 0, G, c, 1, ~0ull, (const char*)MB, 0, 0, (const char*)(ws + O_WOUT), (size_t)256 * 1024 * 2, (size_t)256 * 1024 * 2, 0};
                pg8::gemm_phase(F.lds, g, S, E);
                if (!L1 && G == 256 && c >= 32) { F.cv_rank = c - 32; F.cv_n = 224; convert_weights_ffn(F, kp, 0); }
            } break;
            case 7: if (SUB_ON(7)) {
                if (L1 || G != 256) for (int rep_ = 0; rep_ < REP(1024); ++rep_) convert_weights_ffn(F, kp, l);
                for (int rep_ = 0; rep_ < REP(2048); ++rep_) norm_pass(F, outp, XC, HB, kin(kp, 7) + l * 1024, mod_l, 3072, L1 ? ML : MT);
            } break;
            case 8: if (SUB_ON(8)) {
                for (int rep_ = 0; rep_ < REP(4096); ++rep_) { EpiSwiglu E{ACT}; const Gemm g{1024, 1024, 1024};
                RectSched S{nMt, 22, 0, G, c, 1, ~0ull, (const char*)HB, 0, 0, (const char*)(ws + O_WFI), (size_t)256 * 1024 * 2, (size_t)256 * 1024 * 2, 0};
                pg8::gemm_phase(F.lds, g, S, E); }
            } break;
            case 9: if (SUB_ON(9)) {
                EpiRes E{outp, XC, outp, XC, mod_l + 5120}; const Gemm g{FFH, FFH, FFH};
                RectSched S{nMt, 4, 0, G, c, 1, ~0ull, (const char*)ACT, 0, 0, (const char*)(ws + O_WFO), (size_t)256 * FFH * 2, (size_t)256 * FFH * 2, 0};
                pg8::gemm_phase(F.lds, g, S, E);
                if (!L1 && G == 256 && c >= 32) { F.cv_rank = c - 32; F.cv_n = 224; convert_weights_main(F, kp, 1); }
            } break;
            }
        }
        if (ph + 1 < args.ph_hi) { GRID_SYNC(ph == 0); }
    }
}

extern "C" void kernel_launch(void* const* d_in, const int* in_sizes, int n_in, void* d_out, int out_size, void* d_ws, size_t ws_size, hipStream_t stream) {
    static int grid = 0;
    if (grid == 0) {
        if (n_in != 26 || out_size != ML * DM || ws_size < O_END) { fprintf(stderr, "kernel_launch: unexpected shapes (n_in %d out %d ws %zu)\n", n_in, out_size, ws_size); grid = -1; return; }
        int dev = 0, cus = 0, per_cu = 0;
        hipGetDevice(&dev); hipDeviceGetAttribute(&cus, hipDeviceAttributeMultiprocessorCount, dev);
        if (hipFuncSetAttribute((const void*)fwd_kernel, hipFuncAttributeMaxDynamicSharedMemorySize, LDS_BYTES) != hipSuccess) { fprintf(stderr, "kernel_launch: hipFuncSetAttribute failed\n"); grid = -1; return; }
        hipOccupancyMaxActiveBlocksPerMultiprocessor(&per_cu, (const void*)fwd_kernel, NTHR, LDS_BYTES);
        if (per_cu < 1) { fprintf(stderr, "kernel_launch: occupancy query says %d blocks/CU\n", per_cu); per_cu = 1; }
        (void)hipGetLastError();
        grid = cus;
        if (grid > 256) grid = 256;
    }
    if (grid < 0) return;
    (void)hipMemsetAsync((char*)d_ws + O_CTL, 0, CTL_ZERO_BYTES, stream);
    Args a{};
    for (int i = 0; i < 26; ++i) a.in[i] = (const float*)d_in[i];
    a.out = (float*)d_out; a.ws = (unsigned char*)d_ws;
#if MK_MULTI
    for (int ph = 0; ph < NPHASE; ++ph) { a.ph_lo = ph; a.ph_hi = ph + 1; hipLaunchKernelGGL(fwd_kernel, dim3(grid), dim3(NTHR), LDS_BYTES, stream, a); }
#else
    a.ph_lo = 0; a.ph_hi = NPHASE;
    void* kargs[] = {&a};
    hipError_t e = hipLaunchCooperativeKernel((const void*)fwd_kernel, dim3(grid), dim3(NTHR), kargs, LDS_BYTES, stream);
    if (e != hipSuccess) fprintf(stderr, "cooperative launch failed: %s (grid %d)\n", hipGetErrorString(e), grid);
#endif
}
```

Measured before the change: 2.546 ms.

## Merge heterogeneous GEMMs into one persistent schedule and split input projection

The GEMM driver now carries per-unit lda/ldb/K-steps and an epilogue selector, so one persistent loop can run GEMMs of different shapes back to back. Phase 1 keeps only 6 of the 8 input-projection column tiles. The other two tiles move into phase 2, which now runs them together with the MLA up-projections, the KV up-projection and the Fourier DFT GEMMs under one interleaved schedule, cutting tail imbalance between separate sub-GEMMs. Several epilogues are also changed to batch their global loads ahead of use, the modulation GEMV loop is unrolled by 16, and a TIME_PH timing hook is added. The risks are extra runtime dispatch in the epilogue, higher register pressure, and a schedule that is now much harder to reason about.

```diff
diff --git a/kernel.hip b/kernel.hip
--- a/kernel.hip
+++ b/kernel.hip
@@ -90,7 +90,7 @@
 __host__ __device__ __forceinline__ int lds_byte(int r, int c) { const int st = (r >> 4) * 2 + (c >> 5), rr = r & 15, cc = c & 31, ob = rr * 64 + cc * 2; return st * 1024 + (ob ^ (((ob >> 9) & 1) << 5)); }
 __host__ __device__ __forceinline__ void stage_rc(int b, int& R, int& C) { const int st = b / 1024, sb = b % 1024, swz = sb ^ (((sb >> 9) & 1) << 5); R = (st >> 1) * 16 + swz / 64; C = (st & 1) * 32 + (swz % 64) / 2; }
 
-struct Unit { int pm, pn, kb; const char* A; const char* B; };
+struct Unit { int pm, pn, kb, epi; const char* A; const char* B; int lda, ldb, nt; };
 struct Gemm { int lda, ldb, K; };
 
 __device__ __forceinline__ void tile_order(int L, int nM, int nN, int& pm, int& pn) {
@@ -104,20 +104,15 @@
 __device__ __forceinline__ void gemm_phase(LAS unsigned char* lds, const Gemm g, const Sched& S, const Epi& E) {
     int tid = threadIdx.x; asm volatile("" : "+v"(tid));
     const int wid = __builtin_amdgcn_readfirstlane(tid >> 6), lane = tid & 63, wr = wid >> 2, wc = wid & 3, fr = lane & 15, fq = lane >> 4;
-    int nt = g.K / BK; asm volatile("" : "+s"(nt));
-    unsigned voffA, voffB;
-    { int R, C; stage_rc(tid * 16, R, C); voffA = (unsigned)(R * g.lda + C) * 2u; voffB = (unsigned)(R * g.ldb + C) * 2u; }
-    const size_t pieceA = (size_t)64 * g.lda * 2, pieceB = (size_t)64 * g.ldb * 2;
+    unsigned Rv, Cv;
+    { int R, C; stage_rc(tid * 16, R, C); Rv = (unsigned)R * 2u; Cv = (unsigned)C * 2u; }
     const size_t kstep = (size_t)(BK * 2);
-    const size_t hstepA = (size_t)HALF * g.lda * 2, hstepB = (size_t)HALF * g.ldb * 2;
     const unsigned ldsw = (unsigned)wid * 1024u;
     const int aoff = lds_byte(wr * 64 + fr, fq * 8), boff = lds_byte(wc * 32 + fr, fq * 8);
 #define PG8_SA(b, h) (((b) * 2 + (h)) * HTB)
 #define PG8_SB(b, h) ((4 + (b) * 2 + (h)) * HTB)
-#define PG8_STAGE_A(bufoff, gbase) do { _Pragma("unroll") for (int _i = 0; _i < 2; ++_i) \
-        __builtin_amdgcn_global_load_lds((const unsigned*)((const char*)(gbase) + _i * pieceA + voffA), (LAS unsigned*)(lds + (bufoff) + ldsw + _i * 8192), 16, 0, 0); } while (0)
-#define PG8_STAGE_B(bufoff, gbase) do { _Pragma("unroll") for (int _i = 0; _i < 2; ++_i) \
-        __builtin_amdgcn_global_load_lds((const unsigned*)((const char*)(gbase) + _i * pieceB + voffB), (LAS unsigned*)(lds + (bufoff) + ldsw + _i * 8192), 16, 0, 0); } while (0)
+#define PG8_STAGE(bufoff, gbase, voff, piece) do { _Pragma("unroll") for (int _i = 0; _i < 2; ++_i) \
+        __builtin_amdgcn_global_load_lds((const unsigned*)((const char*)(gbase) + (size_t)_i * (piece) + (voff)), (LAS unsigned*)(lds + (bufoff) + ldsw + _i * 8192), 16, 0, 0); } while (0)
 #define PG8_LDA(dst, b, h) do { _Pragma("unroll") for (int m = 0; m < 4; ++m) _Pragma("unroll") for (int k = 0; k < 2; ++k) dst[m][k] = *(const LAS bf16x8*)(lds + PG8_SA(b, h) + aoff + m * 2048 + k * 1024); } while (0)
 #define PG8_LDB(dst, b, h) do { _Pragma("unroll") for (int n = 0; n < 2; ++n) _Pragma("unroll") for (int k = 0; k < 2; ++k) dst[n][k] = *(const LAS bf16x8*)(lds + PG8_SB(b, h) + boff + n * 2048 + k * 1024); } while (0)
 #define PG8_MMA(ai, bj, At, Bt) do { __builtin_amdgcn_s_setprio(1); _Pragma("unroll") for (int m = 0; m < 4; ++m) _Pragma("unroll") for (int n = 0; n < 2; ++n) _Pragma("unroll") for (int k = 0; k < 2; ++k) \
@@ -126,8 +121,9 @@
 #define PG8_WAIT_L(n) asm volatile("s_waitcnt lgkmcnt(" #n ")" ::: "memory")
 #define PG8_BAR __builtin_amdgcn_s_barrier()
 #define PG8_SCHED __builtin_amdgcn_sched_barrier(0)
+#define PG8_NEXT(i, u) ((u).lda = g.lda, (u).ldb = g.ldb, (u).nt = g.K / BK, (u).epi = 0, S.next((i), (u)))
     Unit cur, nxt; int ui = 0;
-    if (!S.next(0, cur)) return;
+    if (!PG8_NEXT(0, cur)) return;
     f32x4 acc[2][2][4][2];
 #pragma unroll
     for (int a = 0; a < 2; ++a)
@@ -139,26 +135,33 @@
                 for (int n = 0; n < 2; ++n) acc[a][b][m][n] = (f32x4){0.f, 0.f, 0.f, 0.f};
     bf16x8 At[4][2], B0[2][2], B1[2][2];
     const char* cA = cur.A; const char* cB = cur.B;
-    PG8_STAGE_B(PG8_SB(0, 0), cB); PG8_STAGE_B(PG8_SB(0, 1), cB + hstepB); PG8_STAGE_A(PG8_SA(0, 0), cA); PG8_STAGE_A(PG8_SA(0, 1), cA + hstepA);
+    unsigned vAc = Rv * (unsigned)cur.lda + Cv, vBc = Rv * (unsigned)cur.ldb + Cv;
+    size_t pAc = (size_t)128 * cur.lda, pBc = (size_t)128 * cur.ldb;
+    PG8_STAGE(PG8_SB(0, 0), cB, vBc, pBc); PG8_STAGE(PG8_SB(0, 1), cB + 2 * pBc, vBc, pBc); PG8_STAGE(PG8_SA(0, 0), cA, vAc, pAc); PG8_STAGE(PG8_SA(0, 1), cA + 2 * pAc, vAc, pAc);
     if (wr == 1) PG8_BAR;
     PG8_WAIT_V(2); PG8_BAR;
-    PG8_STAGE_B(PG8_SB(1, 0), cB + kstep); PG8_STAGE_A(PG8_SA(1, 0), cA + kstep); PG8_STAGE_B(PG8_SB(1, 1), cB + hstepB + kstep);
+    PG8_STAGE(PG8_SB(1, 0), cB + kstep, vBc, pBc); PG8_STAGE(PG8_SA(1, 0), cA + kstep, vAc, pAc); PG8_STAGE(PG8_SB(1, 1), cB + 2 * pBc + kstep, vBc, pBc);
     PG8_WAIT_V(6); PG8_BAR;
     for (;;) {
-        const bool has_next = S.next(ui + 1, nxt);
-        const char* nA = has_next ? nxt.A : cA; const char* nB = has_next ? nxt.B : cB;
+        const bool has_next = PG8_NEXT(ui + 1, nxt);
+        if (!has_next) nxt = cur;
+        const char* nA = nxt.A; const char* nB = nxt.B;
+        const unsigned vAn = Rv * (unsigned)nxt.lda + Cv, vBn = Rv * (unsigned)nxt.ldb + Cv;
+        const size_t pAn = (size_t)128 * nxt.lda, pBn = (size_t)128 * nxt.ldb;
+        int nt = cur.nt; asm volatile("" : "+s"(nt));
         for (int t = 0; t < nt; t += 2) {
             const bool last = (t == nt - 2);
             const char* a1 = cA + (size_t)(t + 1) * kstep;
             const char* a2 = last ? nA : cA + (size_t)(t + 2) * kstep; const char* b2 = last ? nB : cB + (size_t)(t + 2) * kstep;
             const char* a3 = a2 + kstep; const char* b3 = b2 + kstep;
-            PG8_LDB(B0, 0, 0); PG8_LDB(B1, 0, 1); PG8_SCHED; PG8_LDA(At, 0, 0); PG8_STAGE_A(PG8_SA(1, 1), a1 + hstepA);
+            const unsigned vA2 = last ? vAn : vAc, vB2 = last ? vBn : vBc; const size_t pA2 = last ? pAn : pAc, pB2 = last ? pBn : pBc;
+            PG8_LDB(B0, 0, 0); PG8_LDB(B1, 0, 1); PG8_SCHED; PG8_LDA(At, 0, 0); PG8_STAGE(PG8_SA(1, 1), a1 + 2 * pAc, vAc, pAc);
             PG8_WAIT_V(8); PG8_WAIT_L(0); PG8_BAR; PG8_MMA(0, 0, At, B0); PG8_MMA(0, 1, At, B1); PG8_BAR; PG8_SCHED;
-            PG8_LDA(At, 0, 1); PG8_STAGE_B(PG8_SB(0, 0), b2); PG8_STAGE_B(PG8_SB(0, 1), b2 + hstepB); PG8_STAGE_A(PG8_SA(0, 0), a2);
+            PG8_LDA(At, 0, 1); PG8_STAGE(PG8_SB(0, 0), b2, vB2, pB2); PG8_STAGE(PG8_SB(0, 1), b2 + 2 * pB2, vB2, pB2); PG8_STAGE(PG8_SA(0, 0), a2, vA2, pA2);
             PG8_WAIT_V(8); PG8_WAIT_L(0); PG8_BAR; PG8_MMA(1, 0, At, B0); PG8_MMA(1, 1, At, B1); PG8_BAR; PG8_SCHED;
-            PG8_LDB(B0, 1, 0); PG8_LDB(B1, 1, 1); PG8_SCHED; PG8_LDA(At, 1, 0); PG8_STAGE_A(PG8_SA(0, 1), a2 + hstepA);
+            PG8_LDB(B0, 1, 0); PG8_LDB(B1, 1, 1); PG8_SCHED; PG8_LDA(At, 1, 0); PG8_STAGE(PG8_SA(0, 1), a2 + 2 * pA2, vA2, pA2);
             PG8_WAIT_V(8); PG8_WAIT_L(0); PG8_BAR; PG8_MMA(0, 0, At, B0); PG8_MMA(0, 1, At, B1); PG8_BAR; PG8_SCHED;
-            PG8_LDA(At, 1, 1); PG8_STAGE_B(PG8_SB(1, 0), b3); PG8_STAGE_B(PG8_SB(1, 1), b3 + hstepB); PG8_STAGE_A(PG8_SA(1, 0), a3);
+            PG8_LDA(At, 1, 1); PG8_STAGE(PG8_SB(1, 0), b3, vB2, pB2); PG8_STAGE(PG8_SB(1, 1), b3 + 2 * pB2, vB2, pB2); PG8_STAGE(PG8_SA(1, 0), a3, vA2, pA2);
             PG8_WAIT_V(8); PG8_WAIT_L(0); PG8_BAR; PG8_MMA(1, 0, At, B0); PG8_MMA(1, 1, At, B1); PG8_BAR; PG8_SCHED;
         }
         if (wr == 0) PG8_BAR;
@@ -174,15 +177,14 @@
 #pragma unroll
                         for (int n = 0; n < 2; ++n) acc[a][b][m][n] = (f32x4){0.f, 0.f, 0.f, 0.f};
         }
-        cur = nxt; cA = nA; cB = nB; ++ui;
+        cur = nxt; cA = nA; cB = nB; vAc = vAn; vBc = vBn; pAc = pAn; pBc = pBn; ++ui;
         if (wr == 1) PG8_BAR;
     }
     PG8_WAIT_V(0);
     PG8_BAR;
 #undef PG8_SA
 #undef PG8_SB
-#undef PG8_STAGE_A
-#undef PG8_STAGE_B
+#undef PG8_STAGE
 #undef PG8_LDA
 #undef PG8_LDB
 #undef PG8_MMA
@@ -190,6 +192,7 @@
 #undef PG8_WAIT_L
 #undef PG8_BAR
 #undef PG8_SCHED
+#undef PG8_NEXT
 }
 }
 using pg8::Unit; using pg8::Gemm;
@@ -199,8 +202,10 @@
 struct RectSched {
     int nM, nN, pm0, G, c, nkb; unsigned long long pnmap;
     const char* A0; size_t dA1, dA2; const char* B; size_t strideAm, strideBn, strideBk;
-    __device__ __forceinline__ bool next(int i, Unit& u) const {
-        const int ti = i / nkb, kb = i - ti * nkb; const long L = (long)ti * G + c; if (L >= (long)nM * nN) return false;
+    __device__ __forceinline__ int count() const { return nM * nN; }
+    __device__ __forceinline__ bool next(int i, Unit& u) const { const int ti = i / nkb, kb = i - ti * nkb; return at((long)ti * G + c, kb, u); }
+    __device__ __forceinline__ bool at(long L, int kb, Unit& u) const {
+        if (L >= (long)nM * nN) return false;
         int pm, pn; pg8::tile_order((int)L, nM, nN, pm, pn);
         if (pnmap != ~0ull) pn = (int)((pnmap >> (4 * pn)) & 15ull);
         u.pm = pm + pm0; u.pn = pn; u.kb = kb;
@@ -385,13 +390,17 @@
         for (int bj = 0; bj < 2; ++bj)
 #pragma unroll
             for (int n = 0; n < 2; ++n) g[bj][n] = *(const f32x4*)(gqn + 32 * bj + 16 * n + 4 * fq);
+        f32x2 stv[2][4];
+#pragma unroll
+        for (int ai = 0; ai < 2; ++ai)
+#pragma unroll
+            for (int m = 0; m < 4; ++m) stv[ai][m] = *(const f32x2*)(stat_cq + ((size_t)u.pm * 256 + 128 * ai + 64 * wr + 16 * m + fr) * 8 + 2 * fq);
 #pragma unroll
         for (int ai = 0; ai < 2; ++ai)
 #pragma unroll
             for (int m = 0; m < 4; ++m) {
                 const int rt = 128 * ai + 64 * wr + 16 * m + fr; const size_t row = (size_t)u.pm * 256 + rt;
-                const f32x4 s0 = *(const f32x4*)(stat_cq + row * 8), s1 = *(const f32x4*)(stat_cq + row * 8 + 4);
-                const float rs = rsqrtf(((s0[0] + s0[1]) + (s0[2] + s0[3]) + (s1[0] + s1[1]) + (s1[2] + s1[3])) * (1.0f / 384.0f) + EPS);
+                const float rs = rsqrtf(fq_sum(stv[ai][m][0] + stv[ai][m][1]) * (1.0f / 384.0f) + EPS);
                 if (u.pn < 2) {
                     f32x4 a[2][2], o[2][2];
 #pragma unroll
@@ -429,13 +438,17 @@
         for (int bj = 0; bj < 2; ++bj)
 #pragma unroll
             for (int n = 0; n < 2; ++n) g[bj][n] = *(const f32x4*)(gkn + 32 * bj + 16 * n + 4 * fq);
+        float stv[2][4];
+#pragma unroll
+        for (int ai = 0; ai < 2; ++ai)
+#pragma unroll
+            for (int m = 0; m < 4; ++m) stv[ai][m] = stat_ckv[((size_t)u.pm * 256 + 128 * ai + 64 * wr + 16 * m + fr) * 4 + fq];
 #pragma unroll
         for (int ai = 0; ai < 2; ++ai)
 #pragma unroll
             for (int m = 0; m < 4; ++m) {
                 const int rt = 128 * ai + 64 * wr + 16 * m + fr; const size_t row = (size_t)u.pm * 256 + rt;
-                const f32x4 s0 = *(const f32x4*)(stat_ckv + row * 4);
-                const float rs = rsqrtf(((s0[0] + s0[1]) + (s0[2] + s0[3])) * (1.0f / 256.0f) + EPS);
+                const float rs = rsqrtf(fq_sum(stv[ai][m]) * (1.0f / 256.0f) + EPS);
                 const size_t key = (size_t)ri.b * NKEY + (ri.ctx ? rt : 256 + ri.tok0 + rt);
                 f32x4 a[2][2], o[2][2];
 #pragma unroll
@@ -497,24 +510,44 @@
     __device__ __forceinline__ bool operator()(Acc& acc, const Unit& u, int wr, int wc, int fr_, int fq_) const {
         int fr = fr_, fq = fq_; asm volatile("" : "+v"(fr), "+v"(fq));
         const int kb = u.kb; const int c0 = u.pn * 256 + 32 * wc + 8 * fq;
+        const unsigned char* gp0 = G8 + ((size_t)u.pm * 256 + 64 * wr + fr) * 3072 + c0;
+        if (kb < 2) {
+            u32x2 wa[2][4][2], wb[2][4][2];
+#pragma unroll
+            for (int ai = 0; ai < 2; ++ai)
+#pragma unroll
+                for (int m = 0; m < 4; ++m)
+#pragma unroll
+                    for (int bj = 0; bj < 2; ++bj) { const unsigned char* gp = gp0 + (size_t)(128 * ai + 16 * m) * 3072 + 128 * bj;
+                        wa[ai][m][bj] = *(const u32x2*)(gp + kb * 1024); wb[ai][m][bj] = *(const u32x2*)(gp + (kb + 1) * 1024); }
+#pragma unroll
+            for (int ai = 0; ai < 2; ++ai)
+#pragma unroll
+                for (int m = 0; m < 4; ++m)
+#pragma unroll
+                    for (int bj = 0; bj < 2; ++bj)
+#pragma unroll
+                        for (int n = 0; n < 2; ++n) { const f32x4 ga = uq8x4(n ? wa[ai][m][bj].y : wa[ai][m][bj].x), gb = uq8x4(n ? wb[ai][m][bj].y : wb[ai][m][bj].x);
+                            f32x4 r; r[0] = ga[0] * __builtin_amdgcn_rcpf(gb[0]); r[1] = ga[1] * __builtin_amdgcn_rcpf(gb[1]); r[2] = ga[2] * __builtin_amdgcn_rcpf(gb[2]); r[3] = ga[3] * __builtin_amdgcn_rcpf(gb[3]); acc[ai][bj][m][n] *= r; }
+            return true;
+        }
+        u32x2 wg[2][4][2];
+#pragma unroll
+        for (int ai = 0; ai < 2; ++ai)
+#pragma unroll
+            for (int m = 0; m < 4; ++m)
+#pragma unroll
+                for (int bj = 0; bj < 2; ++bj) wg[ai][m][bj] = *(const u32x2*)(gp0 + (size_t)(128 * ai + 16 * m) * 3072 + 128 * bj + 2048);
 #pragma unroll
         for (int ai = 0; ai < 2; ++ai)
 #pragma unroll
             for (int m = 0; m < 4; ++m) {
                 const size_t row = (size_t)u.pm * 256 + 128 * ai + 64 * wr + 16 * m + fr;
-                const unsigned char* gp = G8 + row * 3072 + c0;
-#pragma unroll
-                for (int bj = 0; bj < 2; ++bj) {
-                    if (kb < 2) { const u32x2 wa = *(const u32x2*)(gp + kb * 1024 + 128 * bj), wb = *(const u32x2*)(gp + (kb + 1) * 1024 + 128 * bj);
-#pragma unroll
-                        for (int n = 0; n < 2; ++n) { const f32x4 ga = uq8x4(n ? wa.y : wa.x), gb = uq8x4(n ? wb.y : wb.x);
-                            f32x4 r; r[0] = ga[0] * __builtin_amdgcn_rcpf(gb[0]); r[1] = ga[1] * __builtin_amdgcn_rcpf(gb[1]); r[2] = ga[2] * __builtin_amdgcn_rcpf(gb[2]); r[3] = ga[3] * __builtin_amdgcn_rcpf(gb[3]); acc[ai][bj][m][n] *= r; } }
-                    else { const u32x2 wc2 = *(const u32x2*)(gp + 2048 + 128 * bj);
-                        const f32x4 g0 = uq8x4(wc2.x) * (1.0f / 255.0f), g1 = uq8x4(wc2.y) * (1.0f / 255.0f);
-                        *(u32x4*)(MB + row * 1024 + c0 + 128 * bj) = pk8(acc[ai][bj][m][0] * g0, acc[ai][bj][m][1] * g1); }
-                }
+#pragma unroll
+                for (int bj = 0; bj < 2; ++bj) { const f32x4 g0 = uq8x4(wg[ai][m][bj].x) * (1.0f / 255.0f), g1 = uq8x4(wg[ai][m][bj].y) * (1.0f / 255.0f);
+                    *(u32x4*)(MB + row * 1024 + c0 + 128 * bj) = pk8(acc[ai][bj][m][0] * g0, acc[ai][bj][m][1] * g1); }
             }
-        return kb < 2;
+        return false;
     }
 };
 
@@ -532,16 +565,22 @@
 #pragma unroll
             for (int n = 0; n < 2; ++n) gv[bj][n] = *(const f32x4*)(gate + s * 6144 + c0 + 128 * bj + 16 * n);
 #pragma unroll
-        for (int ai = 0; ai < 2; ++ai)
-#pragma unroll
-            for (int m = 0; m < 4; ++m) {
-                const size_t off = (size_t)(128 * ai + 64 * wr + 16 * m + fr) * 1024 + c0;
+        for (int ai = 0; ai < 2; ++ai) {
+            f32x4 xi[4][2][2];
+#pragma unroll
+            for (int m = 0; m < 4; ++m)
 #pragma unroll
                 for (int bj = 0; bj < 2; ++bj)
 #pragma unroll
-                    for (int n = 0; n < 2; ++n) { const f32x4 xi = *(const f32x4*)(xin + off + 128 * bj + 16 * n); *(f32x4*)(xout + off + 128 * bj + 16 * n) = xi + gv[bj][n] * acc[ai][bj][m][n]; }
-                asm volatile("" ::: "memory");
-            }
+                    for (int n = 0; n < 2; ++n) xi[m][bj][n] = *(const f32x4*)(xin + (size_t)(128 * ai + 64 * wr + 16 * m + fr) * 1024 + c0 + 128 * bj + 16 * n);
+#pragma unroll
+            for (int m = 0; m < 4; ++m)
+#pragma unroll
+                for (int bj = 0; bj < 2; ++bj)
+#pragma unroll
+                    for (int n = 0; n < 2; ++n) *(f32x4*)(xout + (size_t)(128 * ai + 64 * wr + 16 * m + fr) * 1024 + c0 + 128 * bj + 16 * n) = xi[m][bj][n] + gv[bj][n] * acc[ai][bj][m][n];
+            asm volatile("" ::: "memory");
+        }
         return false;
     }
 };
@@ -1011,9 +1050,13 @@
 #pragma unroll
         for (int s = 0; s < 9; ++s) acc[s] = 0.f;
         const float* wp = wmod + (size_t)l * 1024 * 6144 + n0 + F.lane;
-        for (int k = F.wave * 128; k < F.wave * 128 + 128; ++k) { const float w = wp[(size_t)k * 6144];
-#pragma unroll
-            for (int s = 0; s < 9; ++s) acc[s] += sl[s * 1024 + k] * w; }
+        for (int k0 = F.wave * 128; k0 < F.wave * 128 + 128; k0 += 16) { float w[16];
+#pragma unroll
+            for (int j = 0; j < 16; ++j) w[j] = wp[(size_t)(k0 + j) * 6144];
+#pragma unroll
+            for (int j = 0; j < 16; ++j)
+#pragma unroll
+                for (int s = 0; s < 9; ++s) acc[s] += sl[s * 1024 + k0 + j] * w[j]; }
 #pragma unroll
         for (int s = 0; s < 9; ++s) red[(F.wave * 9 + s) * 64 + F.lane] = acc[s];
         __syncthreads();
@@ -1059,8 +1102,9 @@
 
 struct F1Sched {
     int nb_tok, G, c, row0, rows_per_b, nunits; const char* A; const char* PF;
-    __device__ __forceinline__ bool next(int i, Unit& u) const {
-        const long L = (long)i * G + c; if (L >= nunits) return false;
+    __device__ __forceinline__ bool next(int i, Unit& u) const { return at((long)i * G + c, u); }
+    __device__ __forceinline__ bool at(long L, Unit& u) const {
+        if (L >= nunits) return false;
         const int j = (int)L % nb_tok, bg = (int)L / nb_tok, gch = bg & 3, b = bg >> 2;
         u.pm = b * 4 + gch; u.pn = j; u.kb = 0; u.A = A; u.B = PF + ((size_t)(row0 + b * rows_per_b + j * 256) * 512 + gch * 128) * 2; return true;
     }
@@ -1075,11 +1119,40 @@
     }
 };
 
+
+struct P2Sched {
+    RectSched sq, suq, sukv; F1Sched sf1, sf1c; int n0, n1, n2, n3, n4, G, c;
+    __device__ __forceinline__ bool next(int i, Unit& u) const {
+        const long L = (long)i * G + ((i & 1) ? (G - 1 - c) : c);
+        if (L >= n4) return false;
+        if (L < n0) { u.lda = 1024; u.ldb = 1024; u.nt = 16; u.epi = 0; return sq.at(L, 0, u); }
+        if (L < n1) { u.lda = 384; u.ldb = 384; u.nt = 6; u.epi = 1; return suq.at(L - n0, 0, u); }
+        if (L < n2) { u.lda = 256; u.ldb = 256; u.nt = 4; u.epi = 2; return sukv.at(L - n1, 0, u); }
+        if (L < n3) { u.lda = 128; u.ldb = 512; u.nt = 2; u.epi = 3; return sf1.at(L - n2, u); }
+        u.lda = 128; u.ldb = 512; u.nt = 2; u.epi = 4; return sf1c.at(L - n3, u);
+    }
+};
+struct P2Epi {
+    EpiIn e0; EpiUq e1; EpiUkv e2; EpiF1 e3, e4;
+    __device__ __forceinline__ bool operator()(Acc& acc, const Unit& u, int wr, int wc, int fr, int fq) const {
+        switch (u.epi) {
+        case 0: return e0(acc, u, wr, wc, fr, fq);
+        case 1: return e1(acc, u, wr, wc, fr, fq);
+        case 2: return e2(acc, u, wr, wc, fr, fq);
+        case 3: return e3(acc, u, wr, wc, fr, fq);
+        default: return e4(acc, u, wr, wc, fr, fq);
+        }
+    }
+};
+
 #ifndef DIAG_SUB
 #define DIAG_SUB -1
 #endif
 #ifndef TIME_REP
 #define TIME_REP 0
+#endif
+#ifndef TIME_PH
+#define TIME_PH -1
 #endif
 #define REP(b) ((TIME_REP & (b)) ? 2 : 1)
 #define SUB_ON(k) (DIAG_SUB < 0 || DIAG_SUB == (k))
@@ -1089,7 +1162,7 @@
 #define PART_ON(b) ((DIAG_PART & (b)) != 0)
 __global__ void __launch_bounds__(NTHR, 2) fwd_kernel(Args args) {
     extern __shared__ __attribute__((aligned(16))) unsigned char lds_raw[];
-    const int c = (int)blockIdx.x, G = (int)gridDim.x;
+    const int c = (int)blockIdx.x;
 #if !MK_MULTI
     cg::grid_group grid = cg::this_grid();
     if (threadIdx.x < 2) ((volatile LAS unsigned*)((LAS unsigned char*)lds_raw + LDS_MISC))[threadIdx.x] = 0u;
@@ -1099,19 +1172,35 @@
 #else
 #define GRID_SYNC(first) do {} while (0)
 #endif
+    bool rep_done = false;
     for (int ph = args.ph_lo; ph < args.ph_hi; ++ph) {
         KP kp = (KP)__builtin_amdgcn_kernarg_segment_ptr(); asm volatile("" : "+s"(kp));
+        int G = (int)gridDim.x; asm volatile("" : "+s"(G));
         int tid_ = threadIdx.x; asm volatile("" : "+v"(tid_));
         Ctx F; F.lds = (LAS unsigned char*)lds_raw; F.tid = tid_; F.lane = tid_ & 63; F.wave = __builtin_amdgcn_readfirstlane(tid_ >> 6);
         F.G = G; F.vcu = (G % 8 == 0) ? (c % 8) * (G / 8) + c / 8 : c; F.cv_rank = F.vcu; F.cv_n = G;
         unsigned char* ws = kws(kp); F.ws = ws; float* const outp = kout(kp);
-        const float* mod = (const float*)(ws + O_MOD);
-        const float* ropeA = (const float*)(ws + O_ROPEA); const float* ropeB = (const float*)(ws + O_ROPEB);
-        float* stat_cq = (float*)(ws + O_STATCQ); float* stat_ckv = (float*)(ws + O_STATCKV);
-        bf16* HB = (bf16*)(ws + O_HB); bf16* PF = (bf16*)(ws + O_PF); bf16* QA = (bf16*)(ws + O_QA); bf16* QBN = (bf16*)(ws + O_QBN); bf16* QBR = (bf16*)(ws + O_QBR);
-        bf16* CQ = (bf16*)(ws + O_CQ); bf16* CKV = (bf16*)(ws + O_CKV); bf16* KA = (bf16*)(ws + O_KA); bf16* VA = (bf16*)(ws + O_VA); bf16* KB = (bf16*)(ws + O_KB); bf16* VB = (bf16*)(ws + O_VB);
-        bf16* GT = (bf16*)(ws + O_G); bf16* ACT = (bf16*)(ws + O_G); bf16* MB = HB; bf16* YC = PF;
-        float* XC = (float*)(ws + O_XC);
+#define mod ((const float*)(ws + O_MOD))
+#define ropeA ((const float*)(ws + O_ROPEA))
+#define ropeB ((const float*)(ws + O_ROPEB))
+#define stat_cq ((float*)(ws + O_STATCQ))
+#define stat_ckv ((float*)(ws + O_STATCKV))
+#define HB ((bf16*)(ws + O_HB))
+#define PF ((bf16*)(ws + O_PF))
+#define QA ((bf16*)(ws + O_QA))
+#define QBN ((bf16*)(ws + O_QBN))
+#define QBR ((bf16*)(ws + O_QBR))
+#define CQ ((bf16*)(ws + O_CQ))
+#define CKV ((bf16*)(ws + O_CKV))
+#define KA ((bf16*)(ws + O_KA))
+#define VA ((bf16*)(ws + O_VA))
+#define KB ((bf16*)(ws + O_KB))
+#define VB ((bf16*)(ws + O_VB))
+#define GT ((bf16*)(ws + O_G))
+#define ACT ((bf16*)(ws + O_G))
+#define MB HB
+#define YC PF
+#define XC ((float*)(ws + O_XC))
         if (ph == 0) { if (SUB_ON(10))
             for (int rep_ = 0; rep_ < REP(1); ++rep_) { mod_items(F, kp); table_items(F); convert_weights_main(F, kp, 0); }
         } else {
@@ -1129,24 +1218,24 @@
             case 1: if (SUB_ON(1)) {
                 EpiIn E{QA, KA, VA, CQ, CKV, KB, PF, GT, stat_cq, stat_ckv, kin(kp, 9) + l * 64, kin(kp, 10) + l * 64, kin(kp, 18) + l * 32, kin(kp, 19) + l * 3072, ropeA, ropeB};
                 const Gemm g{1024, 1024, 1024};
-                RectSched S{L1 ? 64 : 72, 8, 0, G, c, 1, ~0ull, (const char*)HB, 0, 0, (const char*)(ws + O_WIN), (size_t)256 * 1024 * 2, (size_t)256 * 1024 * 2, 0};
+                RectSched S{L1 ? 64 : 72, 6, 0, G, c, 1, 0x765432ull, (const char*)HB, 0, 0, (const char*)(ws + O_WIN), (size_t)256 * 1024 * 2, (size_t)256 * 1024 * 2, 0};
                 pg8::gemm_phase(F.lds, g, S, E);
-                if (L1) { RectSched S2{8, 3, 64, G, c, 1, 0x542ull, (const char*)HB, 0, 0, (const char*)(ws + O_WIN), (size_t)256 * 1024 * 2, (size_t)256 * 1024 * 2, 0};
+                if (L1) { RectSched S2{8, 3, 64, G, (c + 128) % G, 1, 0x542ull, (const char*)HB, 0, 0, (const char*)(ws + O_WIN), (size_t)256 * 1024 * 2, (size_t)256 * 1024 * 2, 0};
                     pg8::gemm_phase(F.lds, g, S2, E); }
             } break;
             case 2: if (SUB_ON(2)) {
-                for (int rep_ = 0; rep_ < REP(4); ++rep_) { EpiUq E{QBN, QBR, stat_cq, kin(kp, 15) + l * 64, kin(kp, 17) + l * 32, ropeB}; const Gemm g{384, 384, 384};
-                  RectSched S{L1 ? 64 : 72, 3, 0, G, c, 1, ~0ull, (const char*)CQ, 0, 0, (const char*)(ws + O_WUQ), (size_t)256 * 384 * 2, (size_t)256 * 384 * 2, 0};
-                  pg8::gemm_phase(F.lds, g, S, E); }
-                for (int rep_ = 0; rep_ < REP(8); ++rep_) { EpiUkv E{KB, VB, stat_ckv, kin(kp, 16) + l * 64}; const Gemm g{256, 256, 256};
-                  RectSched S{72, 4, 0, G, c, 1, ~0ull, (const char*)CKV, 0, 0, (const char*)(ws + O_WUKV), (size_t)256 * 256 * 2, (size_t)256 * 256 * 2, 0};
-                  pg8::gemm_phase(F.lds, g, S, E); }
-                for (int rep_ = 0; rep_ < REP(16); ++rep_) { EpiF1 E{ZT, 2048}; const Gemm g{128, 512, 128};
-                  F1Sched S{8, G, c, 0, 2048, 256, (const char*)(ws + O_DFTC), (const char*)PF};
-                  pg8::gemm_phase(F.lds, g, S, E); }
-                if (!L1) { EpiF1 E{ZTC, 256}; const Gemm g{128, 512, 128};
-                  F1Sched S{1, G, c, ML, 256, 32, (const char*)(ws + O_DFTC), (const char*)PF};
-                  pg8::gemm_phase(F.lds, g, S, E); }
+                const int nMl = L1 ? 64 : 72;
+                P2Sched S;
+                S.sq = RectSched{nMl, 2, 0, G, c, 1, ~0ull, (const char*)HB, 0, 0, (const char*)(ws + O_WIN), (size_t)256 * 1024 * 2, (size_t)256 * 1024 * 2, 0};
+                S.suq = RectSched{nMl, 3, 0, G, c, 1, ~0ull, (const char*)CQ, 0, 0, (const char*)(ws + O_WUQ), (size_t)256 * 384 * 2, (size_t)256 * 384 * 2, 0};
+                S.sukv = RectSched{72, 4, 0, G, c, 1, ~0ull, (const char*)CKV, 0, 0, (const char*)(ws + O_WUKV), (size_t)256 * 256 * 2, (size_t)256 * 256 * 2, 0};
+                S.sf1 = F1Sched{8, G, c, 0, 2048, 256, (const char*)(ws + O_DFTC), (const char*)PF};
+                S.sf1c = F1Sched{1, G, c, ML, 256, L1 ? 0 : 32, (const char*)(ws + O_DFTC), (const char*)PF};
+                S.n0 = nMl * 2; S.n1 = S.n0 + nMl * 3; S.n2 = S.n1 + 72 * 4; S.n3 = S.n2 + 256; S.n4 = S.n3 + (L1 ? 0 : 32); S.G = G; S.c = c;
+                P2Epi E{EpiIn{QA, KA, VA, CQ, CKV, KB, PF, GT, stat_cq, stat_ckv, kin(kp, 9) + l * 64, kin(kp, 10) + l * 64, kin(kp, 18) + l * 32, kin(kp, 19) + l * 3072, ropeA, ropeB},
+                        EpiUq{QBN, QBR, stat_cq, kin(kp, 15) + l * 64, kin(kp, 17) + l * 32, ropeB}, EpiUkv{KB, VB, stat_ckv, kin(kp, 16) + l * 64}, EpiF1{ZT, 2048}, EpiF1{ZTC, 256}};
+                const Gemm g{1024, 1024, 1024};
+                pg8::gemm_phase(F.lds, g, S, E);
             } break;
             case 3: if (SUB_ON(3)) {
                 LAS unsigned char* shm = F.lds;
@@ -1222,6 +1311,7 @@
             }
         }
         if (ph + 1 < args.ph_hi) { GRID_SYNC(ph == 0); }
+        if (TIME_PH >= 0 && ph == TIME_PH && !rep_done) { rep_done = true; --ph; }
     }
 }
 
```

After: 2.449 ms. 1.04x faster.
